# Kernel tuning notes

Hardware: AMD Instinct MI355X
Metric: run time of the kernel (lower is better)

## Reference

```python
"""Hybrid interleaved backbone block for a diffusion / flow-matching generator over latent tokens.

Inputs
  x      (BATCH, SEQ, D_MODEL)      noisy latent tokens on a grid GRID_W wide (row = t // GRID_W, col = t % GRID_W)
  c      (BATCH, D_MODEL)           per-sample conditioning (timestep embedding + pooled condition)
  ctx    (BATCH, CTX_LEN, D_MODEL)  context tokens (plain sequence, no grid, no position)
  c_ctx  (D_MODEL,)                 learned constant modulation vector for context tokens
  plus per-layer weights (leading axis = layer, or = use-count of a mixer type).
Output
  latent stream (BATCH, SEQ, D_MODEL) after DEPTH post-norm layers.

Layer i uses token mixer (i mod 4): 0 bidirectional RG-LRU recurrent block, 1 differential attention,
2 bidirectional chunkwise retention, 3 banded-window grouped-query attention with sink logits; every layer
is followed by a squared-ReLU MLP. Each sub-layer: x <- LayerNorm(alpha * x + gate * f(x * (1 + scale) + shift)).
Context tokens are an un-noised prefix sharing all weights, modulated by c_ctx, reading only context tokens;
latent tokens read all latent and all context tokens.
"""
import math
import jax, jax.numpy as jnp
from jax import lax

D_MODEL = 2048
BATCH = 4
SEQ = 2048
DEPTH = 4

GRID_W = 64
CTX_LEN = 256
N_MIXERS = 4
DEEPNORM_ALPHA = (2 * DEPTH) ** 0.25
DEEPNORM_BETA = (8 * DEPTH) ** -0.25
LN_EPS = 1e-5
ADA_CHUNKS = 6
D_FF = 4 * D_MODEL
BLOCK = 128
ROPE_BASE = 10000.0
NEG_INF = -1e30

LRU_WIDTH = D_MODEL
LRU_BLOCK_W = 256
LRU_BLOCKS = LRU_WIDTH // LRU_BLOCK_W
LRU_CONV_W = 4
LRU_C = 8.0

DIF_HEADS = 16
DIF_DH = 64
DIF_DV = 2 * DIF_DH

RET_HEADS = 8
RET_DK = D_MODEL // RET_HEADS
RET_DV = 2 * RET_DK
RET_CHUNK = 128

SWA_HEADS = 32
SWA_KV_HEADS = 8
SWA_GROUP = SWA_HEADS // SWA_KV_HEADS
SWA_DH = 64
WINDOW = 128

F32 = jnp.float32


def layer_norm(x, g, b):
    xf = x.astype(F32)
    mu = jnp.mean(xf, -1, keepdims=True)
    var = jnp.mean(jnp.square(xf - mu), -1, keepdims=True)
    y = (xf - mu) * lax.rsqrt(var + LN_EPS)
    return (y * g.astype(F32) + b.astype(F32)).astype(x.dtype)


def rms_norm(x, g=None):
    xf = x.astype(F32)
    y = xf * lax.rsqrt(jnp.mean(jnp.square(xf), -1, keepdims=True) + LN_EPS)
    if g is not None:
        y = y * g.astype(F32)
    return y.astype(x.dtype)


def axial_rope_tables(rows, head_dim):
    row = jnp.repeat(jnp.arange(rows, dtype=F32), GRID_W)
    col = jnp.tile(jnp.arange(GRID_W, dtype=F32), rows)
    half = head_dim // 2
    inv_freq = ROPE_BASE ** (-jnp.arange(0, half, 2, dtype=F32) / half)
    ang_r = row[:, None] * inv_freq[None, :]
    ang_c = col[:, None] * inv_freq[None, :]
    ang = jnp.concatenate([ang_r, ang_r, ang_c, ang_c], -1)
    return jnp.cos(ang), jnp.sin(ang)


def apply_rope(x, cos, sin):
    shape = (1, cos.shape[0]) + (1,) * (x.ndim - 3) + (cos.shape[1],)
    x1, x2, x3, x4 = jnp.split(x, 4, axis=-1)
    rot = jnp.concatenate([-x2, x1, -x4, x3], -1)
    return (x * cos.reshape(shape) + rot * sin.reshape(shape)).astype(x.dtype)


def squared_relu_mlp(u, w1, w2):
    return jnp.square(jax.nn.relu(u @ w1)) @ w2


def depthwise_conv_centred(x, w, b):
    k = w.shape[0]
    left = k // 2
    right = k - 1 - left
    y = lax.conv_general_dilated(x, w[:, None, :], (1,), [(left, right)],
                                 dimension_numbers=('NWC', 'WIO', 'NWC'),
                                 feature_group_count=x.shape[-1])
    return y + b


def block_diag(x, w):
    nb, bw, _ = w.shape
    xb = x.reshape(x.shape[:-1] + (nb, bw))
    return jnp.einsum('bsnc,ncd->bsnd', xb, w).reshape(x.shape)


def rglru_coeffs(xc, w_gate, b_gate, lam):
    r = jax.nn.sigmoid((block_diag(xc, w_gate[0]) + b_gate[0]).astype(F32))
    i = jax.nn.sigmoid((block_diag(xc, w_gate[1]) + b_gate[1]).astype(F32))
    log_a = -LRU_C * r * jax.nn.softplus(-lam.astype(F32))
    a = jnp.exp(log_a)
    b = jnp.sqrt(-jnp.expm1(2.0 * log_a)) * (i * xc.astype(F32))
    return a, b


def linear_scan(a, b, h0=None):
    def combine(left, right):
        return left[0] * right[0], right[0] * left[1] + right[1]
    a_cum, h = lax.associative_scan(combine, (a, b), axis=1)
    if h0 is not None:
        h = h + a_cum * h0[:, None, :]
    return h


def rglru_direction(x_c, x_l, w_gate, b_gate, lam, reverse):
    fl = (lambda t: jnp.flip(t, 1)) if reverse else (lambda t: t)
    a_c, b_c = rglru_coeffs(fl(x_c), w_gate, b_gate, lam)
    h_c = linear_scan(a_c, b_c)
    a_l, b_l = rglru_coeffs(fl(x_l), w_gate, b_gate, lam)
    h_l = linear_scan(a_l, b_l, h_c[:, -1])
    return fl(h_c), fl(h_l)


def rglru_mixer(u_lat, u_ctx, w_in, conv_w, conv_b, gate_w, gate_b, lam, w_out, ctx_out):
    def branches(u):
        gate_br, rec_br = jnp.split(u @ w_in, 2, -1)
        return jax.nn.gelu(gate_br), depthwise_conv_centred(rec_br, conv_w, conv_b)
    gate_c, x_c = branches(u_ctx)
    gate_l, x_l = branches(u_lat)
    hc_f, hl_f = rglru_direction(x_c, x_l, gate_w[0], gate_b[0], lam[0], False)
    hc_b, hl_b = rglru_direction(x_c, x_l, gate_w[1], gate_b[1], lam[1], True)
    y_lat = (gate_l * (hl_f + hl_b).astype(gate_l.dtype)) @ w_out
    if not ctx_out:
        return y_lat, None
    y_ctx = (gate_c * (hc_f + hc_b).astype(gate_c.dtype)) @ w_out
    return y_lat, y_ctx


def diff_attention_mixer(u_lat, u_ctx, w_qkv, lam, subln, w_out, cos, sin, layer_idx, ctx_out):
    B, S, _ = u_lat.shape
    scale = DIF_DH ** -0.5
    lam_init = 0.8 - 0.6 * math.exp(-0.3 * layer_idx)
    lam_full = (jnp.exp(jnp.sum(lam[0] * lam[1]).astype(F32))
                - jnp.exp(jnp.sum(lam[2] * lam[3]).astype(F32)) + lam_init)

    def proj(u):
        q, k, v = jnp.split(u @ w_qkv, 3, -1)
        n = u.shape[:2]
        return (q.reshape(n + (DIF_HEADS, 2, DIF_DH)), k.reshape(n + (DIF_HEADS, 2, DIF_DH)),
                v.reshape(n + (DIF_HEADS, DIF_DV)))

    q_l, k_l, v_l = proj(u_lat)
    q_c, k_c, v_c = proj(u_ctx)
    q_l = apply_rope(q_l, cos, sin)
    k_l = apply_rope(k_l, cos, sin)
    k_all = jnp.concatenate([k_l, k_c], 1)
    v_all = jnp.concatenate([v_l, v_c], 1)

    def attend(q, k, v):
        s = jnp.einsum('bqhmd,bkhmd->bhmqk', q, k).astype(F32) * scale
        p = jax.nn.softmax(s, -1)
        attn = p[:, :, 0] - lam_full * p[:, :, 1]
        return jnp.einsum('bhqk,bkhe->bqhe', attn.astype(v.dtype), v)

    def finish(o):
        o = rms_norm(o, subln) * (1.0 - lam_init)
        return o.reshape(o.shape[:2] + (DIF_HEADS * DIF_DV,)) @ w_out

    nb = S // BLOCK
    q_blocks = jnp.moveaxis(q_l.reshape(B, nb, BLOCK, DIF_HEADS, 2, DIF_DH), 1, 0)
    o = lax.map(lambda qb: attend(qb, k_all, v_all), q_blocks)
    y_lat = finish(jnp.moveaxis(o, 0, 1).reshape(B, S, DIF_HEADS, DIF_DV))
    if not ctx_out:
        return y_lat, None
    y_ctx = finish(attend(q_c, k_c, v_c))
    return y_lat, y_ctx


def retention_log_decays():
    log_gf = jnp.log1p(-jnp.exp2(-5.0 - jnp.arange(RET_HEADS, dtype=F32)))
    return log_gf, log_gf[::-1]


def retention_intra(q, k, v, log_gf, log_gb):
    C = q.shape[2]
    idx = jnp.arange(C)
    rel = (idx[:, None] - idx[None, :]).astype(F32)
    lg = jnp.where(rel[None] >= 0, log_gf[:, None, None], log_gb[:, None, None])
    decay = jnp.exp(jnp.abs(rel)[None] * lg)
    s = jnp.einsum('bnihd,bnjhd->bnhij', q, k) * decay
    return jnp.einsum('bnhij,bnjhe->bnihe', s, v)


def retention_inter(q, k, v, log_g, state0=None):
    B, N, C, H, dk = q.shape
    dv = v.shape[-1]
    pos = jnp.arange(C, dtype=F32)[:, None]
    q_dec = jnp.exp((pos + 1.0) * log_g)
    k_dec = jnp.exp((C - 1.0 - pos) * log_g)
    c_dec = jnp.exp(C * log_g)[:, None, None]
    if state0 is None:
        state0 = jnp.zeros((B, H, dk, dv), F32)

    def step(R, xs):
        qc, kc, vc = xs
        out = jnp.einsum('bihd,bhde->bihe', qc * q_dec[:, :, None], R)
        R = c_dec * R + jnp.einsum('bjhd,bjhe->bhde', kc * k_dec[:, :, None], vc)
        return R, out

    R, out = lax.scan(step, state0, (jnp.moveaxis(q, 1, 0), jnp.moveaxis(k, 1, 0), jnp.moveaxis(v, 1, 0)))
    return jnp.moveaxis(out, 0, 1), R


def retention_mixer(u_lat, u_ctx, w_qkvg, w_out, ctx_out):
    log_gf, log_gb = retention_log_decays()

    def proj(u):
        q, k, v, g = jnp.split(u @ w_qkvg, [D_MODEL, 2 * D_MODEL, 2 * D_MODEL + RET_HEADS * RET_DV], -1)
        n = u.shape[:2]
        q = q.reshape(n + (RET_HEADS, RET_DK)).astype(F32) * (RET_DK ** -0.5)
        k = k.reshape(n + (RET_HEADS, RET_DK)).astype(F32)
        v = v.reshape(n + (RET_HEADS, RET_DV)).astype(F32)
        return q, k, v, g

    def chunks(t):
        return t.reshape((t.shape[0], t.shape[1] // RET_CHUNK, RET_CHUNK) + t.shape[2:])

    def unchunk(t):
        return t.reshape((t.shape[0], t.shape[1] * t.shape[2]) + t.shape[3:])

    def rev(t):
        return jnp.flip(t, 1)

    def finish(q, k, v, g, inter_f, inter_b):
        B, S = q.shape[:2]
        o = unchunk(retention_intra(chunks(q), chunks(k), chunks(v), log_gf, log_gb) + inter_f) + rev(unchunk(inter_b))
        o = rms_norm(o).reshape(B, S, RET_HEADS * RET_DV)
        return (jax.nn.silu(g) * o.astype(g.dtype)) @ w_out

    q_c, k_c, v_c, g_c = proj(u_ctx)
    q_l, k_l, v_l, g_l = proj(u_lat)
    inter_cf, s_f = retention_inter(chunks(q_c), chunks(k_c), chunks(v_c), log_gf)
    inter_cb, s_b = retention_inter(chunks(rev(q_c)), chunks(rev(k_c)), chunks(rev(v_c)), log_gb)
    inter_lf, _ = retention_inter(chunks(q_l), chunks(k_l), chunks(v_l), log_gf, s_f)
    inter_lb, _ = retention_inter(chunks(rev(q_l)), chunks(rev(k_l)), chunks(rev(v_l)), log_gb, s_b)
    y_lat = finish(q_l, k_l, v_l, g_l, inter_lf, inter_lb)
    if not ctx_out:
        return y_lat, None
    y_ctx = finish(q_c, k_c, v_c, g_c, inter_cf, inter_cb)
    return y_lat, y_ctx


def window_gqa_mixer(u_lat, u_ctx, w_qkv, sink, w_out, cos, sin, ctx_out):
    B, S, _ = u_lat.shape
    L = u_ctx.shape[1]
    scale = SWA_DH ** -0.5

    def proj(u):
        q, k, v = jnp.split(u @ w_qkv, [SWA_HEADS * SWA_DH, (SWA_HEADS + SWA_KV_HEADS) * SWA_DH], -1)
        n = u.shape[:2]
        return (q.reshape(n + (SWA_KV_HEADS, SWA_GROUP, SWA_DH)), k.reshape(n + (SWA_KV_HEADS, SWA_DH)),
                v.reshape(n + (SWA_KV_HEADS, SWA_DH)))

    q_l, k_l, v_l = proj(u_lat)
    q_c, k_c, v_c = proj(u_ctx)
    q_l = apply_rope(q_l, cos, sin)
    k_l = apply_rope(k_l, cos, sin)
    sink_hg = sink.astype(F32).reshape(SWA_KV_HEADS, SWA_GROUP)

    def softmax_with_sink(s):
        col = jnp.broadcast_to(sink_hg[None, :, :, None, None], s.shape[:-1] + (1,))
        return jax.nn.softmax(jnp.concatenate([s, col], -1), -1)[..., :-1]

    span = BLOCK + 2 * WINDOW
    k_pad = jnp.pad(k_l, ((0, 0), (WINDOW, WINDOW), (0, 0), (0, 0)))
    v_pad = jnp.pad(v_l, ((0, 0), (WINDOW, WINDOW), (0, 0), (0, 0)))
    rel = (jnp.arange(span)[None, :] - WINDOW) - jnp.arange(BLOCK)[:, None]
    band = jnp.abs(rel) <= WINDOW

    def block(n):
        start = n * BLOCK
        qb = lax.dynamic_slice_in_dim(q_l, start, BLOCK, 1)
        kb = lax.dynamic_slice_in_dim(k_pad, start, span, 1)
        vb = lax.dynamic_slice_in_dim(v_pad, start, span, 1)
        kpos = start - WINDOW + jnp.arange(span)
        valid = band & ((kpos >= 0) & (kpos < S))[None, :]
        s_win = jnp.where(valid, jnp.einsum('bqhgd,bshd->bhgqs', qb, kb).astype(F32) * scale, NEG_INF)
        s_ctx = jnp.einsum('bqhgd,bchd->bhgqc', qb, k_c).astype(F32) * scale
        p = softmax_with_sink(jnp.concatenate([s_win, s_ctx], -1)).astype(vb.dtype)
        return (jnp.einsum('bhgqs,bshd->bqhgd', p[..., :span], vb)
                + jnp.einsum('bhgqc,bchd->bqhgd', p[..., span:], v_c))

    o = lax.map(block, jnp.arange(S // BLOCK))
    y_lat = jnp.moveaxis(o, 0, 1).reshape(B, S, SWA_HEADS * SWA_DH) @ w_out
    if not ctx_out:
        return y_lat, None
    s_cc = jnp.einsum('bqhgd,bchd->bhgqc', q_c, k_c).astype(F32) * scale
    o_c = jnp.einsum('bhgqc,bchd->bqhgd', softmax_with_sink(s_cc).astype(v_c.dtype), v_c)
    y_ctx = o_c.reshape(B, L, SWA_HEADS * SWA_DH) @ w_out
    return y_lat, y_ctx


def setup_inputs(seed: int = 0) -> dict:
    key = jax.random.key(seed)
    ks = iter(jax.random.split(key, 32))
    D = D_MODEL

    def nrm(shape, scale):
        return jax.random.normal(next(ks), shape, F32) * scale

    def uses(kind):
        return len(range(kind, DEPTH, N_MIXERS))

    def lru_lambda_init(shape):
        a = jax.random.uniform(next(ks), shape, F32, 0.9, 0.999) ** (1.0 / LRU_C)
        return jnp.log(a) - jnp.log1p(-a)

    nA, nB, nC, nD = uses(0), uses(1), uses(2), uses(3)
    beta = DEEPNORM_BETA
    inputs = {}
    inputs['x'] = nrm((BATCH, SEQ, D), 1.0)
    inputs['c'] = nrm((BATCH, D), 1.0)
    inputs['ctx'] = nrm((BATCH, CTX_LEN, D), 1.0)
    inputs['c_ctx'] = nrm((D,), 1.0)
    inputs['ada_w'] = nrm((DEPTH, D, ADA_CHUNKS * D), 0.5 * D ** -0.5)
    inputs['ada_b'] = nrm((DEPTH, ADA_CHUNKS * D), 0.02)
    inputs['ln_g'] = 1.0 + nrm((DEPTH, 2, D), 0.02)
    inputs['ln_b'] = nrm((DEPTH, 2, D), 0.02)
    inputs['mlp_w1'] = nrm((DEPTH, D, D_FF), D ** -0.5)
    inputs['mlp_w2'] = nrm((DEPTH, D_FF, D), beta * D_FF ** -0.5)
    inputs['lru_w_in'] = nrm((nA, D, 2 * LRU_WIDTH), D ** -0.5)
    inputs['lru_conv_w'] = nrm((nA, LRU_CONV_W, LRU_WIDTH), LRU_CONV_W ** -0.5)
    inputs['lru_conv_b'] = nrm((nA, LRU_WIDTH), 0.02)
    inputs['lru_gate_w'] = nrm((nA, 2, 2, LRU_BLOCKS, LRU_BLOCK_W, LRU_BLOCK_W), LRU_BLOCK_W ** -0.5)
    inputs['lru_gate_b'] = nrm((nA, 2, 2, LRU_WIDTH), 0.02)
    inputs['lru_lambda'] = lru_lambda_init((nA, 2, LRU_WIDTH))
    inputs['lru_w_out'] = nrm((nA, LRU_WIDTH, D), beta * LRU_WIDTH ** -0.5)
    inputs['dif_w_qkv'] = nrm((nB, D, 3 * DIF_HEADS * DIF_DV), D ** -0.5)
    inputs['dif_lambda'] = nrm((nB, 4, DIF_DH), 0.1)
    inputs['dif_subln'] = 1.0 + nrm((nB, DIF_DV), 0.02)
    inputs['dif_w_out'] = nrm((nB, DIF_HEADS * DIF_DV, D), beta * (DIF_HEADS * DIF_DV) ** -0.5)
    inputs['ret_w_qkvg'] = nrm((nC, D, 2 * D + 2 * RET_HEADS * RET_DV), D ** -0.5)
    inputs['ret_w_out'] = nrm((nC, RET_HEADS * RET_DV, D), beta * (RET_HEADS * RET_DV) ** -0.5)
    inputs['swa_w_qkv'] = nrm((nD, D, (SWA_HEADS + 2 * SWA_KV_HEADS) * SWA_DH), D ** -0.5)
    inputs['swa_sink'] = nrm((nD, SWA_HEADS), 0.5)
    inputs['swa_w_out'] = nrm((nD, SWA_HEADS * SWA_DH, D), beta * (SWA_HEADS * SWA_DH) ** -0.5)
    return inputs


def reference(x, c, ctx, c_ctx, ada_w, ada_b, ln_g, ln_b, mlp_w1, mlp_w2,
              lru_w_in, lru_conv_w, lru_conv_b, lru_gate_w, lru_gate_b, lru_lambda, lru_w_out,
              dif_w_qkv, dif_lambda, dif_subln, dif_w_out,
              ret_w_qkvg, ret_w_out,
              swa_w_qkv, swa_sink, swa_w_out):
    ROWS = x.shape[1] // GRID_W
    cos_d, sin_d = axial_rope_tables(ROWS, DIF_DH)
    cos_w, sin_w = axial_rope_tables(ROWS, SWA_DH)
    h = x
    hc = ctx
    for i in range(DEPTH):
        kind, j = i % N_MIXERS, i // N_MIXERS
        ctx_out = i < DEPTH - 1
        m = jax.nn.silu(c) @ ada_w[i] + ada_b[i]
        mc = jax.nn.silu(c_ctx) @ ada_w[i] + ada_b[i]
        sh1, sc1, g1, sh2, sc2, g2 = jnp.split(m[:, None, :], ADA_CHUNKS, -1)
        csh1, csc1, cg1, csh2, csc2, cg2 = jnp.split(mc, ADA_CHUNKS, -1)
        u_l = h * (1 + sc1) + sh1
        u_c = hc * (1 + csc1) + csh1
        if kind == 0:
            y_l, y_c = rglru_mixer(u_l, u_c, lru_w_in[j], lru_conv_w[j], lru_conv_b[j], lru_gate_w[j],
                                   lru_gate_b[j], lru_lambda[j], lru_w_out[j], ctx_out)
        elif kind == 1:
            y_l, y_c = diff_attention_mixer(u_l, u_c, dif_w_qkv[j], dif_lambda[j], dif_subln[j], dif_w_out[j],
                                            cos_d, sin_d, i, ctx_out)
        elif kind == 2:
            y_l, y_c = retention_mixer(u_l, u_c, ret_w_qkvg[j], ret_w_out[j], ctx_out)
        else:
            y_l, y_c = window_gqa_mixer(u_l, u_c, swa_w_qkv[j], swa_sink[j], swa_w_out[j], cos_w, sin_w, ctx_out)
        h = layer_norm(DEEPNORM_ALPHA * h + g1 * y_l, ln_g[i, 0], ln_b[i, 0])
        f_l = squared_relu_mlp(h * (1 + sc2) + sh2, mlp_w1[i], mlp_w2[i])
        h = layer_norm(DEEPNORM_ALPHA * h + g2 * f_l, ln_g[i, 1], ln_b[i, 1])
        if ctx_out:
            hc = layer_norm(DEEPNORM_ALPHA * hc + cg1 * y_c, ln_g[i, 0], ln_b[i, 0])
            f_c = squared_relu_mlp(hc * (1 + csc2) + csh2, mlp_w1[i], mlp_w2[i])
            hc = layer_norm(DEEPNORM_ALPHA * hc + cg2 * f_c, ln_g[i, 1], ln_b[i, 1])
    return h
```

## Files before the change

### kernel.hip

```cpp
#include <hip/hip_runtime.h>
#include <cstdio>
#include <cstdint>

#ifndef MK_MULTI
#define MK_MULTI 0
#endif

#define LAS __attribute__((address_space(3)))
#define GAS __attribute__((address_space(1)))
typedef unsigned short bf16_t;
typedef short bf16x8 __attribute__((ext_vector_type(8)));
typedef float f32x4 __attribute__((ext_vector_type(4)));
typedef float f32x2 __attribute__((ext_vector_type(2)));
typedef float f32x16 __attribute__((ext_vector_type(16)));
typedef unsigned u32x4 __attribute__((ext_vector_type(4)));
typedef unsigned u32x2 __attribute__((ext_vector_type(2)));

constexpr int D = 2048, NB = 4, SEQ = 2048, CTX = 256, DEPTH = 4, FF = 8192;
constexpr int RL = NB * SEQ, RC = NB * CTX, R = RL + RC;
constexpr int NTOK = SEQ + CTX;
constexpr float LN_EPS = 1e-5f;
constexpr float ALPHA = 1.681792830507429f;
constexpr float LOG2E = 1.4426950408889634f;
constexpr int MODW = 6 * D;

constexpr size_t MiB = (size_t)1 << 20;
constexpr size_t WS_CTL = 0, CTL_BYTES = 1 * MiB;
constexpr size_t WS_MOD = 1 * MiB;
constexpr size_t WS_SP = 2 * MiB;
constexpr size_t WS_PART = 3 * MiB;
constexpr size_t WS_W = 11 * MiB;
constexpr size_t W_LRU_IN = WS_W, W_LRU_G = WS_W + 16 * MiB, W_LRU_OUT = WS_W + 20 * MiB, W_DIF_QKV = WS_W + 28 * MiB, W_DIF_OUT = WS_W + 52 * MiB,
                 W_RET_QKVG = WS_W + 60 * MiB, W_RET_OUT = WS_W + 108 * MiB, W_SWA_QKV = WS_W + 124 * MiB, W_SWA_OUT = WS_W + 136 * MiB,
                 W_MLP1 = WS_W + 144 * MiB, W_MLP2 = WS_W + 272 * MiB;
constexpr size_t WS_H = 411 * MiB, WS_T = 483 * MiB, WS_U = 555 * MiB, WS_X = 591 * MiB;
constexpr size_t X_ACT = WS_X;
constexpr size_t X_PC = WS_X + 36 * MiB, X_HL = WS_X + 144 * MiB, X_CIN = WS_X + 508 * MiB;
constexpr size_t X_GG = WS_X, X_REC = WS_X + 36 * MiB, X_XCB = WS_X + 108 * MiB, X_XCF = WS_X + 144 * MiB, X_AB = WS_X + 216 * MiB, X_BB = WS_X + 360 * MiB,
                 X_CARRY = WS_X + 504 * MiB, X_YIN = WS_X + 512 * MiB;
constexpr size_t X_Q1 = WS_X, X_K1 = WS_X + 36 * MiB, X_VT1 = WS_X + 72 * MiB, X_OD = WS_X + 108 * MiB, X_DO = WS_X + 252 * MiB;
constexpr size_t X_Q2 = WS_X, X_K2 = WS_X + 36 * MiB, X_KTF = WS_X + 72 * MiB, X_KTB = WS_X + 108 * MiB, X_A3 = WS_X + 144 * MiB, X_B3 = WS_X + 252 * MiB,
                 X_KVT = WS_X + 468 * MiB, X_O2 = X_KVT, X_RO = WS_X, X_SG = WS_T;
constexpr size_t X_Q3 = WS_X, X_K3 = WS_X + 36 * MiB, X_VT3 = WS_X + 48 * MiB, X_AO = WS_X + 60 * MiB;
constexpr size_t X_PARTK = WS_X + 160 * MiB;
constexpr size_t WS_END = WS_X + 756 * MiB;

__device__ __forceinline__ unsigned cvt_pk_bf16(float lo, float hi) { unsigned r; asm volatile("v_cvt_pk_bf16_f32 %0, %1, %2" : "=v"(r) : "v"(lo), "v"(hi)); return r; }
__device__ __forceinline__ bf16_t f2bf(float x) { return (bf16_t)(cvt_pk_bf16(x, 0.f) & 0xffffu); }
__device__ __forceinline__ u32x2 pk4(f32x4 v) { u32x2 w; w.x = cvt_pk_bf16(v[0], v[1]); w.y = cvt_pk_bf16(v[2], v[3]); return w; }
__device__ __forceinline__ float bf2f(bf16_t u) { return __uint_as_float(((unsigned)u) << 16); }
__device__ __forceinline__ float ex2(float x) { return __builtin_amdgcn_exp2f(x); }
__device__ __forceinline__ float rcpf(float x) { return __builtin_amdgcn_rcpf(x); }
__device__ __forceinline__ float sigmoidf(float x) { return rcpf(1.f + ex2(-x * LOG2E)); }
__device__ __forceinline__ float siluf(float x) { return x * sigmoidf(x); }
__device__ __forceinline__ float gelu_tanh(float x) { const float z = 0.7978845608028654f * (x + 0.044715f * x * x * x); return x * rcpf(1.f + ex2(-2.f * LOG2E * z)); }
__device__ __forceinline__ int mod_row(int row) { return row < RL ? (row >> 11) : 4; }
__device__ __forceinline__ float wave_sum(float v) {
#pragma unroll
    for (int o = 1; o < 64; o <<= 1) v += __shfl_xor(v, o);
    return v;
}
__device__ __forceinline__ float ret_log2g(int h) {
    const float x = ex2(-5.f - (float)h);
    const float s = x * (1.f + x * (0.5f + x * (1.f / 3.f + x * (0.25f + x * (0.2f + x * (1.f / 6.f + x * (1.f / 7.f)))))));
    return -s * LOG2E;
}

namespace pg8 {
constexpr int BM = 256, BK = 64, HALF = 128, HTB = HALF * BK * 2, STAGE_BYTES = 8 * HTB, NXCD = 8, WGM = 8;
__host__ __device__ __forceinline__ int lds_byte(int r, int c) { const int st = (r >> 4) * 2 + (c >> 5), rr = r & 15, cc = c & 31, ob = rr * 64 + cc * 2; return st * 1024 + (ob ^ (((ob >> 9) & 1) << 5)); }
__host__ __device__ __forceinline__ void stage_rc(int b, int& Rr, int& C) { const int st = b / 1024, sb = b % 1024, swz = sb ^ (((sb >> 9) & 1) << 5); Rr = (st >> 1) * 16 + swz / 64; C = (st & 1) * 32 + (swz % 64) / 2; }

struct Unit { const char* a; const char* b; int pm, pn, nt, aux; };

template <class Map> struct Order {
    int nM, nN, nwg, G, c, nt; Map map;
    __device__ __forceinline__ void init(int nM_, int nN_, int G_, int c_, int K_, const Map& m) { nM = nM_; nN = nN_; nwg = nM_ * nN_; G = G_; c = c_; nt = K_ / BK; map = m; }
    __device__ __forceinline__ bool next(int i, Unit& u) const {
        const long Lx = (long)i * G + c; if (Lx >= nwg) return false;
        int wgid = (int)Lx; { const int q = nwg / NXCD, r = nwg % NXCD, xcd = wgid % NXCD, off = wgid / NXCD; wgid = (xcd < r ? xcd * (q + 1) : r * (q + 1) + (xcd - r) * q) + off; }
        const int nig = WGM * nN, gid = wgid / nig, fm = gid * WGM, gsz = (nM - fm) < WGM ? (nM - fm) : WGM;
        u.pm = fm + ((wgid % nig) % gsz); u.pn = (wgid % nig) / gsz; u.nt = nt; u.aux = 0; map(u); return true;
    }
};

template <class Epi, class Sched, bool ALIGN_EPI>
__device__ __forceinline__ void gemm_phase(LAS unsigned char* lds, const int tid, const int K, const int lda, const int ldb, const Sched& S, const Epi& E) {
    const int wid = __builtin_amdgcn_readfirstlane(tid >> 6), lane = tid & 63, wr = wid >> 2, wc = wid & 3, fr = lane & 15, fq = lane >> 4;
    unsigned voffA[2], voffB[2];
#pragma unroll
    for (int i = 0; i < 2; ++i) { int Rr, C; stage_rc(tid * 16 + i * 8192, Rr, C); voffA[i] = (unsigned)(Rr * lda + C) * 2u; voffB[i] = (unsigned)(Rr * ldb + C) * 2u; }
    const size_t kstep = (size_t)(BK * 2);
    const size_t hstepA = (size_t)HALF * lda * 2, hstepB = (size_t)HALF * ldb * 2;
    const unsigned ldsw = (unsigned)wid * 1024u;
    const int aoff = lds_byte(wr * 64 + fr, fq * 8), boff = lds_byte(wc * 32 + fr, fq * 8);
#define PG8_SA(b, h) (((b) * 2 + (h)) * HTB)
#define PG8_SB(b, h) ((4 + (b) * 2 + (h)) * HTB)
#define PG8_STAGE(bufoff, gbase, voff) do { _Pragma("unroll") for (int _i = 0; _i < 2; ++_i) \
        __builtin_amdgcn_global_load_lds((const unsigned*)((const char*)(gbase) + (voff)[_i]), (LAS unsigned*)(lds + (bufoff) + ldsw + _i * 8192), 16, 0, 0); } while (0)
#define PG8_LDA(dst, b, h) do { _Pragma("unroll") for (int m = 0; m < 4; ++m) _Pragma("unroll") for (int k = 0; k < 2; ++k) dst[m][k] = *(const LAS bf16x8*)(lds + PG8_SA(b, h) + aoff + m * 2048 + k * 1024); } while (0)
#define PG8_LDB(dst, b, h) do { _Pragma("unroll") for (int n = 0; n < 2; ++n) _Pragma("unroll") for (int k = 0; k < 2; ++k) dst[n][k] = *(const LAS bf16x8*)(lds + PG8_SB(b, h) + boff + n * 2048 + k * 1024); } while (0)
#define PG8_MMA(ai, bj, At, Bt) do { __builtin_amdgcn_s_setprio(1); _Pragma("unroll") for (int m = 0; m < 4; ++m) _Pragma("unroll") for (int n = 0; n < 2; ++n) _Pragma("unroll") for (int k = 0; k < 2; ++k) \
        acc[ai][bj][m][n] = __builtin_amdgcn_mfma_f32_16x16x32_bf16(Bt[n][k], At[m][k], acc[ai][bj][m][n], 0, 0, 0); __builtin_amdgcn_s_setprio(0); } while (0)
#define PG8_WAIT_V(n) asm volatile("s_waitcnt vmcnt(" #n ")" ::: "memory")
#define PG8_WAIT_L(n) asm volatile("s_waitcnt lgkmcnt(" #n ")" ::: "memory")
#define PG8_BAR __builtin_amdgcn_s_barrier()
#define PG8_SCHED __builtin_amdgcn_sched_barrier(0)
    Unit cur, nxt; int ui = 0;
    if (!S.next(0, cur)) return;
    f32x4 acc[2][2][4][2];
#pragma unroll
    for (int a = 0; a < 2; ++a)
#pragma unroll
        for (int b = 0; b < 2; ++b)
#pragma unroll
            for (int m = 0; m < 4; ++m)
#pragma unroll
                for (int n = 0; n < 2; ++n) acc[a][b][m][n] = (f32x4){0.f, 0.f, 0.f, 0.f};
    bf16x8 At[4][2], B0[2][2], B1[2][2];
    const char* cA = cur.a; const char* cB = cur.b;
    PG8_STAGE(PG8_SB(0, 0), cB, voffB); PG8_STAGE(PG8_SB(0, 1), cB + hstepB, voffB); PG8_STAGE(PG8_SA(0, 0), cA, voffA); PG8_STAGE(PG8_SA(0, 1), cA + hstepA, voffA);
    if (wr == 1) PG8_BAR;
    PG8_WAIT_V(2); PG8_BAR;
    PG8_STAGE(PG8_SB(1, 0), cB + kstep, voffB); PG8_STAGE(PG8_SA(1, 0), cA + kstep, voffA); PG8_STAGE(PG8_SB(1, 1), cB + hstepB + kstep, voffB);
    PG8_WAIT_V(6); PG8_BAR;
#pragma unroll 1
    for (;;) {
        const bool has_next = S.next(ui + 1, nxt);
        const char* nA = has_next ? nxt.a : cA; const char* nB = has_next ? nxt.b : cB; const int nt = cur.nt;
#pragma unroll 1
        for (int t = 0; t < nt; t += 2) {
            const bool last = (t == nt - 2);
            const char* a1 = cA + (size_t)(t + 1) * kstep;
            const char* a2 = last ? nA : cA + (size_t)(t + 2) * kstep; const char* b2 = last ? nB : cB + (size_t)(t + 2) * kstep;
            const char* a3 = a2 + kstep; const char* b3 = b2 + kstep;
            PG8_LDB(B0, 0, 0); PG8_LDB(B1, 0, 1); PG8_SCHED; PG8_LDA(At, 0, 0); PG8_STAGE(PG8_SA(1, 1), a1 + hstepA, voffA);
            PG8_WAIT_V(8); PG8_WAIT_L(0); PG8_BAR; PG8_MMA(0, 0, At, B0); PG8_MMA(0, 1, At, B1); PG8_BAR; PG8_SCHED;
            PG8_LDA(At, 0, 1); PG8_STAGE(PG8_SB(0, 0), b2, voffB); PG8_STAGE(PG8_SB(0, 1), b2 + hstepB, voffB); PG8_STAGE(PG8_SA(0, 0), a2, voffA);
            PG8_WAIT_V(8); PG8_WAIT_L(0); PG8_BAR; PG8_MMA(1, 0, At, B0); PG8_MMA(1, 1, At, B1); PG8_BAR; PG8_SCHED;
            PG8_LDB(B0, 1, 0); PG8_LDB(B1, 1, 1); PG8_SCHED; PG8_LDA(At, 1, 0); PG8_STAGE(PG8_SA(0, 1), a2 + hstepA, voffA);
            PG8_WAIT_V(8); PG8_WAIT_L(0); PG8_BAR; PG8_MMA(0, 0, At, B0); PG8_MMA(0, 1, At, B1); PG8_BAR; PG8_SCHED;
            PG8_LDA(At, 1, 1); PG8_STAGE(PG8_SB(1, 0), b3, voffB); PG8_STAGE(PG8_SB(1, 1), b3 + hstepB, voffB); PG8_STAGE(PG8_SA(1, 0), a3, voffA);
            PG8_WAIT_V(8); PG8_WAIT_L(0); PG8_BAR; PG8_MMA(1, 0, At, B0); PG8_MMA(1, 1, At, B1); PG8_BAR; PG8_SCHED;
        }
        if constexpr (ALIGN_EPI) { if (wr == 0) PG8_BAR; }
        { int efr = fr, efq = fq, ewr = wr, ewc = wc; asm volatile("" : "+v"(efr), "+v"(efq), "+s"(ewr), "+s"(ewc));
          E(acc, cur, ewr, ewc, efr, efq); }
        if (!has_next) break;
#pragma unroll
        for (int a = 0; a < 2; ++a)
#pragma unroll
            for (int b = 0; b < 2; ++b)
#pragma unroll
                for (int m = 0; m < 4; ++m)
#pragma unroll
                    for (int n = 0; n < 2; ++n) acc[a][b][m][n] = (f32x4){0.f, 0.f, 0.f, 0.f};
        cur = nxt; cA = nA; cB = nB; ++ui;
        if constexpr (ALIGN_EPI) { if (wr == 1) PG8_BAR; }
    }
    PG8_WAIT_V(0);
    if constexpr (!ALIGN_EPI) { if (wr == 0) PG8_BAR; }
    PG8_BAR;
#undef PG8_SA
#undef PG8_SB
#undef PG8_STAGE
#undef PG8_LDA
#undef PG8_LDB
#undef PG8_MMA
#undef PG8_WAIT_V
#undef PG8_WAIT_L
#undef PG8_BAR
#undef PG8_SCHED
}
}
using pg8::Unit;
typedef f32x4 Acc[2][2][4][2];
#define EPI_ROWS(ai, m) _Pragma("unroll") for (int ai = 0; ai < 2; ++ai) _Pragma("unroll") for (int m = 0; m < 4; ++m)
#define EPI_COLS(bj, n) _Pragma("unroll") for (int bj = 0; bj < 2; ++bj) _Pragma("unroll") for (int n = 0; n < 2; ++n)

struct MapPlain { const char* A; const char* B; size_t astep, bstep;
    __device__ __forceinline__ void operator()(Unit& u) const { u.a = A + (size_t)u.pm * astep; u.b = B + (size_t)u.pn * bstep; } };
struct MapLruGate { const char* XC; const char* WG;
    __device__ __forceinline__ void operator()(Unit& u) const { const int blk = (u.pn >> 1) & 7; u.a = XC + ((size_t)u.pm * 256 * D + blk * 256) * 2; u.b = WG + (size_t)u.pn * 256 * 256 * 2; } };
struct MapRetS { const char* Q; const char* Kk;
    __device__ __forceinline__ void operator()(Unit& u) const { const size_t o = ((size_t)u.pm * 256 * D + u.pn * 256) * 2; u.a = Q + o; u.b = Kk + o; } };
struct MapRetKV { const char* B3; const char* KTf; const char* KTb;
    __device__ __forceinline__ void operator()(Unit& u) const { const int half = u.pn & 1, dir = (u.pn >> 1) & 1, h = u.pn >> 2; const size_t ph = (size_t)u.pm * 8 + h;
        u.a = B3 + ((ph * 512 + half * 256) * 768 + 512) * 2; u.b = (dir ? KTb : KTf) + ph * 256 * 256 * 2; } };
struct MapRetOut { const char* A3; const char* B3;
    __device__ __forceinline__ void operator()(Unit& u) const { const int half = u.pn & 1, h = u.pn >> 1; const size_t ph = (size_t)u.pm * 8 + h;
        u.a = A3 + ((size_t)u.pm * 256 * 8 + h) * 768 * 2; u.b = B3 + (ph * 512 + half * 256) * 768 * 2; } };

struct OrderResid {
    const char* A; const char* W; int K, nfullM, nsplitM, G, c;
    __device__ __forceinline__ bool next(int i, Unit& u) const {
        const int L = i * G + c, nfull = nfullM * 8;
        if (L < nfull) { int wgid = L; { const int q = nfull / 8, xcd = wgid % 8, off = wgid / 8; wgid = xcd * q + off; }
            const int nig = 8 * 8, gid = wgid / nig, fm = gid * 8; u.pm = fm + ((wgid % nig) % 8); u.pn = (wgid % nig) / 8; u.nt = K / 64; u.aux = 0;
            u.a = A + (size_t)u.pm * 256 * K * 2; u.b = W + (size_t)u.pn * 256 * K * 2; return true; }
        const int s = L - nfull; if (s >= nsplitM * 64) return false;
        const int xcd = s & 7, j = s >> 3, combo = (xcd * nsplitM * 8) / 8 + (j >> 3), pn = j & 7, cp = combo >> 3, ks = combo & 7;
        u.pm = nfullM + cp; u.pn = pn; u.nt = K / 512; u.aux = 1 + ks;
        u.a = A + ((size_t)u.pm * 256 * K + ks * (K / 8)) * 2; u.b = W + ((size_t)pn * 256 * K + ks * (K / 8)) * 2; return true;
    }
};
struct EpiResid {
    const float* H; float* T; const float* gate; float* PARTK;
    __device__ __forceinline__ void operator()(const Acc& acc, const Unit& u, int wr, int wc, int fr, int fq) const {
        if (u.aux == 0) {
            EPI_ROWS(ai, m) { const int row = u.pm * 256 + ai * 128 + wr * 64 + m * 16 + fr; const float* gp = gate + (size_t)mod_row(row) * MODW;
                EPI_COLS(bj, n) { const int col = u.pn * 256 + bj * 128 + wc * 32 + n * 16 + fq * 4; const size_t o = (size_t)row * D + col;
                    const f32x4 h = *(const f32x4*)(H + o), g = *(const f32x4*)(gp + col); *(f32x4*)(T + o) = h * ALPHA + g * acc[ai][bj][m][n]; }
                asm volatile("" ::: "memory"); }
        } else {
            float* pb = PARTK + (size_t)(u.aux - 1) * RC * D;
            EPI_ROWS(ai, m) { const int row = u.pm * 256 + ai * 128 + wr * 64 + m * 16 + fr - RL;
                EPI_COLS(bj, n) { const int col = u.pn * 256 + bj * 128 + wc * 32 + n * 16 + fq * 4; *(f32x4*)(pb + (size_t)row * D + col) = acc[ai][bj][m][n]; } }
        }
    }
};
struct EpiMlpUp {
    bf16_t* O;
    __device__ __forceinline__ void operator()(const Acc& acc, const Unit& u, int wr, int wc, int fr, int fq) const {
        EPI_ROWS(ai, m) { const int row = u.pm * 256 + ai * 128 + wr * 64 + m * 16 + fr;
            EPI_COLS(bj, n) { const int col = u.pn * 256 + bj * 128 + wc * 32 + n * 16 + fq * 4; f32x4 v = acc[ai][bj][m][n];
#pragma unroll
                for (int j = 0; j < 4; ++j) { const float r = fmaxf(v[j], 0.f); v[j] = r * r; }
                *(u32x2*)(O + (size_t)row * FF + col) = pk4(v); } }
    }
};
struct EpiLruIn {
    bf16_t* GG; float* REC;
    __device__ __forceinline__ void operator()(const Acc& acc, const Unit& u, int wr, int wc, int fr, int fq) const {
        const bool isg = u.pn < 8;
        EPI_ROWS(ai, m) { const int row = u.pm * 256 + ai * 128 + wr * 64 + m * 16 + fr;
            EPI_COLS(bj, n) { const int col = (u.pn & 7) * 256 + bj * 128 + wc * 32 + n * 16 + fq * 4; f32x4 v = acc[ai][bj][m][n];
                if (isg) {
#pragma unroll
                    for (int j = 0; j < 4; ++j) v[j] = gelu_tanh(v[j]);
                    *(u32x2*)(GG + (size_t)row * D + col) = pk4(v);
                } else *(f32x4*)(REC + (size_t)row * D + col) = v; } }
    }
};
struct EpiLruGate {
    const float* XCF; const float* gb; const float* SP; float* AB; float* BB;
    __device__ __forceinline__ void operator()(const Acc& acc, const Unit& u, int wr, int wc, int fr, int fq) const {
        const int half = u.pn & 1, blk = (u.pn >> 1) & 7, dir = u.pn >> 4;
        EPI_ROWS(ai, m) { const int row = u.pm * 256 + ai * 128 + wr * 64 + m * 16 + fr;
#pragma unroll
            for (int n = 0; n < 2; ++n) { const int ch = blk * 256 + half * 128 + wc * 32 + n * 16 + fq * 4;
                const f32x4 br = *(const f32x4*)(gb + (dir * 2 + 0) * D + ch), bi = *(const f32x4*)(gb + (dir * 2 + 1) * D + ch), sp = *(const f32x4*)(SP + dir * D + ch);
                const f32x4 xc = *(const f32x4*)(XCF + (size_t)row * D + ch); const f32x4 rp = acc[ai][0][m][n] + br, ip = acc[ai][1][m][n] + bi; f32x4 av, bv;
#pragma unroll
                for (int j = 0; j < 4; ++j) { const float r = sigmoidf(rp[j]), ig = sigmoidf(ip[j]); const float la = sp[j] * r; const float a = ex2(la * LOG2E); const float y = 2.f * la;
                    const float om_p = -(y * (1.f + y * (0.5f + y * (1.f / 6.f + y * (1.f / 24.f + y * (1.f / 120.f)))))), om_e = 1.f - ex2(y * LOG2E); const float om = (y > -0.1f) ? om_p : om_e;
                    av[j] = a; bv[j] = sqrtf(fmaxf(om, 0.f)) * ig * xc[j]; }
                const size_t o = ((size_t)dir * R + row) * D + ch; *(f32x4*)(AB + o) = av; *(f32x4*)(BB + o) = bv; }
            asm volatile("" ::: "memory"); }
    }
};
struct EpiQKV {
    bf16_t* Q; bf16_t* K; bf16_t* VT; int kcols, vshift, vheads;
    __device__ __forceinline__ void operator()(const Acc& acc, const Unit& u, int wr, int wc, int fr, int fq) const {
        const int col0 = u.pn * 256; const int type = col0 < D ? 0 : (col0 < D + kcols ? 1 : 2);
        if (type < 2) {
            float revf[4];
#pragma unroll
            for (int j = 0; j < 4; ++j) revf[j] = ex2(-(float)(fq * 4 + j) * (13.287712379549449f / 16.f)) * 0.15915494309189535f;
            const float qs = type == 0 ? 0.125f * LOG2E : 1.f;
            EPI_ROWS(ai, m) { const int row = u.pm * 256 + ai * 128 + wr * 64 + m * 16 + fr; const bool lat = row < RL; const int t = row & (SEQ - 1);
                const float pos = (wc & 1) ? (float)(t & 63) : (float)(t >> 6);
                float cs[4], sn[4];
#pragma unroll
                for (int j = 0; j < 4; ++j) { const float rv = pos * revf[j]; cs[j] = lat ? __builtin_amdgcn_cosf(rv) : 1.f; sn[j] = lat ? __builtin_amdgcn_sinf(rv) : 0.f; }
#pragma unroll
                for (int bj = 0; bj < 2; ++bj) { const f32x4 x0 = acc[ai][bj][m][0], x1 = acc[ai][bj][m][1]; f32x4 y0, y1;
#pragma unroll
                    for (int j = 0; j < 4; ++j) { y0[j] = (x0[j] * cs[j] - x1[j] * sn[j]) * qs; y1[j] = (x1[j] * cs[j] + x0[j] * sn[j]) * qs; }
                    const int col = col0 + bj * 128 + wc * 32 + fq * 4;
                    if (type == 0) { bf16_t* p = Q + (size_t)row * D + col; *(u32x2*)p = pk4(y0); *(u32x2*)(p + 16) = pk4(y1); }
                    else { bf16_t* p = K + (size_t)row * kcols + (col - D); *(u32x2*)p = pk4(y0); *(u32x2*)(p + 16) = pk4(y1); } } }
        } else {
            EPI_ROWS(ai, m) { const int row = u.pm * 256 + ai * 128 + wr * 64 + m * 16 + fr; const bool lat = row < RL;
                const int b = lat ? (row >> 11) : ((row - RL) >> 8), tk = lat ? (row & (SEQ - 1)) : (SEQ + ((row - RL) & (CTX - 1)));
                EPI_COLS(bj, n) { const int vc = col0 - D - kcols + bj * 128 + wc * 32 + n * 16 + fq * 4; const int hh = vc >> vshift, e = vc & ((1 << vshift) - 1);
                    bf16_t* p = VT + ((size_t)(b * vheads + hh) * (1 << vshift) + e) * NTOK + tk; const f32x4 v = acc[ai][bj][m][n];
#pragma unroll
                    for (int j = 0; j < 4; ++j) p[(size_t)j * NTOK] = f2bf(v[j]); } }
        }
    }
};
struct EpiRetQKVG {
    bf16_t* Q2; bf16_t* K2; bf16_t* KTf; bf16_t* KTb; bf16_t* A3; bf16_t* B3; bf16_t* SG;
    __device__ __forceinline__ void operator()(const Acc& acc, const Unit& u, int wr, int wc, int fr, int fq) const {
        const int pn = u.pn;
        if (pn < 8) { const int h = pn; const float lgf = ret_log2g(h), lgb = ret_log2g(7 - h);
            EPI_ROWS(ai, m) { const int pos = ai * 128 + wr * 64 + m * 16 + fr; const int row = u.pm * 256 + pos; const float df = ex2((float)(pos + 1) * lgf), db = ex2((float)(256 - pos) * lgb);
                EPI_COLS(bj, n) { const int d = bj * 128 + wc * 32 + n * 16 + fq * 4; const f32x4 q = acc[ai][bj][m][n] * 0.0625f;
                    *(u32x2*)(Q2 + (size_t)row * D + h * 256 + d) = pk4(q); bf16_t* ap = A3 + ((size_t)row * 8 + h) * 768 + d;
                    *(u32x2*)ap = pk4(q * df); *(u32x2*)(ap + 256) = pk4(q * db); } }
        } else if (pn < 16) { const int h = pn - 8; const float lgf = ret_log2g(h), lgb = ret_log2g(7 - h);
            EPI_ROWS(ai, m) { const int pos = ai * 128 + wr * 64 + m * 16 + fr; const int row = u.pm * 256 + pos; const float df = ex2((float)(255 - pos) * lgf), db = ex2((float)pos * lgb);
                EPI_COLS(bj, n) { const int d = bj * 128 + wc * 32 + n * 16 + fq * 4; const f32x4 k = acc[ai][bj][m][n];
                    *(u32x2*)(K2 + (size_t)row * D + h * 256 + d) = pk4(k); const size_t to = (((size_t)u.pm * 8 + h) * 256 + d) * 256 + pos;
#pragma unroll
                    for (int j = 0; j < 4; ++j) { KTf[to + j * 256] = f2bf(k[j] * df); KTb[to + j * 256] = f2bf(k[j] * db); } } }
        } else if (pn < 32) { const int h = (pn - 16) >> 1, half = (pn - 16) & 1;
            EPI_ROWS(ai, m) { const int pos = ai * 128 + wr * 64 + m * 16 + fr;
                EPI_COLS(bj, n) { const int e = half * 256 + bj * 128 + wc * 32 + n * 16 + fq * 4; const f32x4 v = acc[ai][bj][m][n];
                    bf16_t* p = B3 + (((size_t)u.pm * 8 + h) * 512 + e) * 768 + 512 + pos;
#pragma unroll
                    for (int j = 0; j < 4; ++j) p[j * 768] = f2bf(v[j]); } }
        } else {
            EPI_ROWS(ai, m) { const int row = u.pm * 256 + ai * 128 + wr * 64 + m * 16 + fr;
                EPI_COLS(bj, n) { const int col = (pn - 32) * 256 + bj * 128 + wc * 32 + n * 16 + fq * 4; f32x4 v = acc[ai][bj][m][n];
#pragma unroll
                    for (int j = 0; j < 4; ++j) v[j] = siluf(v[j]);
                    *(u32x2*)(SG + (size_t)row * 4096 + col) = pk4(v); } }
        }
    }
};
struct EpiRetS {
    bf16_t* A3;
    __device__ __forceinline__ void operator()(const Acc& acc, const Unit& u, int wr, int wc, int fr, int fq) const {
        const int h = u.pn; const float lgf = ret_log2g(h), lgb = ret_log2g(7 - h);
        EPI_ROWS(ai, m) { const int i = ai * 128 + wr * 64 + m * 16 + fr; const int row = u.pm * 256 + i;
            EPI_COLS(bj, n) { const int j0 = bj * 128 + wc * 32 + n * 16 + fq * 4; f32x4 v = acc[ai][bj][m][n];
#pragma unroll
                for (int j = 0; j < 4; ++j) { const int rel = i - (j0 + j); v[j] *= rel >= 0 ? ex2((float)rel * lgf) : ex2((float)(-rel) * lgb); }
                *(u32x2*)(A3 + ((size_t)row * 8 + h) * 768 + 512 + j0) = pk4(v); } }
    }
};
struct EpiRetKV {
    float* KVT;
    __device__ __forceinline__ void operator()(const Acc& acc, const Unit& u, int wr, int wc, int fr, int fq) const {
        const int half = u.pn & 1, hd = u.pn >> 1;
        float* base = KVT + (((size_t)u.pm * 16 + hd) * 512 + half * 256) * 256;
        EPI_ROWS(ai, m) { const int r = ai * 128 + wr * 64 + m * 16 + fr;
            EPI_COLS(bj, n) { const int c = bj * 128 + wc * 32 + n * 16 + fq * 4; *(f32x4*)(base + (size_t)r * 256 + c) = acc[ai][bj][m][n]; } }
    }
};
struct EpiRetOut {
    float* O2;
    __device__ __forceinline__ void operator()(const Acc& acc, const Unit& u, int wr, int wc, int fr, int fq) const {
        EPI_ROWS(ai, m) { const int row = u.pm * 256 + ai * 128 + wr * 64 + m * 16 + fr;
            EPI_COLS(bj, n) { const int c = u.pn * 256 + bj * 128 + wc * 32 + n * 16 + fq * 4; *(f32x4*)(O2 + (size_t)row * 4096 + c) = acc[ai][bj][m][n]; } }
    }
};

template <int DV, bool OUTBF>
__device__ __forceinline__ void attn_unit(LAS unsigned char* lds, const int tid, const bf16_t* q, int ldq, const bf16_t* k0, const bf16_t* k1, int ldk,
                                          const bf16_t* vt0, const bf16_t* vt1, int ldvt, int nt0, int nt1, bool band, int qpos0, int kpos0,
                                          bool has_sink, float sink_l2, void* o, int ldo) {
    constexpr int KT_BYTES = 64 * 144, VT_BYTES = DV * 136, BUF = KT_BYTES + VT_BYTES, NV = DV / 64, NDV = DV / 32;
    const int lane = tid & 63, w = tid >> 6, c32 = lane & 31, hi = lane >> 5, srow = tid >> 3, sch = tid & 7;
    bf16x8 qf[4];
#pragma unroll
    for (int ks = 0; ks < 4; ++ks) qf[ks] = *(const bf16x8*)(q + (size_t)(32 * w + c32) * ldq + ks * 16 + hi * 8);
    f32x16 oacc[NDV];
#pragma unroll
    for (int i = 0; i < NDV; ++i)
#pragma unroll
        for (int r = 0; r < 16; ++r) oacc[i][r] = 0.f;
    float m_run = -1e30f, l_run = 0.f;
    const int ntile = nt0 + nt1;
    u32x4 kreg, vreg[NV];
    { const bf16_t* kp = nt0 > 0 ? k0 : k1; const bf16_t* vp = nt0 > 0 ? vt0 : vt1;
      kreg = *(const u32x4*)(kp + (size_t)srow * ldk + sch * 8);
#pragma unroll
      for (int i = 0; i < NV; ++i) vreg[i] = *(const u32x4*)(vp + (size_t)(srow + 64 * i) * ldvt + sch * 8); }
#pragma unroll 1
    for (int t = 0; t < ntile; ++t) {
        LAS unsigned char* kb = lds + (t & 1) * BUF; LAS unsigned char* vb = kb + KT_BYTES;
        *(LAS u32x4*)(kb + srow * 144 + sch * 16) = kreg;
#pragma unroll
        for (int i = 0; i < NV; ++i) { LAS unsigned char* p = vb + (srow + 64 * i) * 136 + sch * 16; *(LAS u32x2*)p = (u32x2){vreg[i].x, vreg[i].y}; *(LAS u32x2*)(p + 8) = (u32x2){vreg[i].z, vreg[i].w}; }
        __syncthreads();
        if (t + 1 < ntile) { const int t1 = t + 1; const bf16_t* kp = t1 < nt0 ? k0 + (size_t)(t1 * 64) * ldk : k1 + (size_t)((t1 - nt0) * 64) * ldk;
            const bf16_t* vp = t1 < nt0 ? vt0 + t1 * 64 : vt1 + (t1 - nt0) * 64;
            kreg = *(const u32x4*)(kp + (size_t)srow * ldk + sch * 8);
#pragma unroll
            for (int i = 0; i < NV; ++i) vreg[i] = *(const u32x4*)(vp + (size_t)(srow + 64 * i) * ldvt + sch * 8); }
        f32x16 sacc[2];
#pragma unroll
        for (int a = 0; a < 2; ++a) {
#pragma unroll
            for (int r = 0; r < 16; ++r) sacc[a][r] = 0.f;
#pragma unroll
            for (int ks = 0; ks < 4; ++ks) { const bf16x8 kf = *(const LAS bf16x8*)(kb + (32 * a + c32) * 144 + ks * 32 + hi * 16); sacc[a] = __builtin_amdgcn_mfma_f32_32x32x16_bf16(kf, qf[ks], sacc[a], 0, 0, 0); }
        }
        if (band && t < nt0) { const int qp = qpos0 + 32 * w + c32;
#pragma unroll
            for (int a = 0; a < 2; ++a)
#pragma unroll
                for (int r = 0; r < 16; ++r) { const int kp = kpos0 + t * 64 + 32 * a + (r & 3) + 8 * (r >> 2) + 4 * hi; const int dlt = kp - qp; if (dlt > 128 || dlt < -128) sacc[a][r] = -INFINITY; } }
        float mx = -INFINITY;
#pragma unroll
        for (int a = 0; a < 2; ++a)
#pragma unroll
            for (int r = 0; r < 16; ++r) mx = fmaxf(mx, sacc[a][r]);
        mx = fmaxf(mx, __shfl_xor(mx, 32));
        const float mnew = fmaxf(m_run, mx), alpha = ex2(m_run - mnew); m_run = mnew;
        float ls = 0.f;
#pragma unroll
        for (int a = 0; a < 2; ++a)
#pragma unroll
            for (int r = 0; r < 16; ++r) { const float p = ex2(sacc[a][r] - mnew); sacc[a][r] = p; ls += p; }
        l_run = l_run * alpha + ls;
#pragma unroll
        for (int i = 0; i < NDV; ++i)
#pragma unroll
            for (int r = 0; r < 16; ++r) oacc[i][r] *= alpha;
        bf16x8 pf[4];
#pragma unroll
        for (int a = 0; a < 2; ++a)
#pragma unroll
            for (int jj = 0; jj < 2; ++jj) { u32x4 wv; wv.x = cvt_pk_bf16(sacc[a][8 * jj + 0], sacc[a][8 * jj + 1]); wv.y = cvt_pk_bf16(sacc[a][8 * jj + 2], sacc[a][8 * jj + 3]);
                wv.z = cvt_pk_bf16(sacc[a][8 * jj + 4], sacc[a][8 * jj + 5]); wv.w = cvt_pk_bf16(sacc[a][8 * jj + 6], sacc[a][8 * jj + 7]); pf[2 * a + jj] = __builtin_bit_cast(bf16x8, wv); }
#pragma unroll
        for (int i = 0; i < NDV; ++i)
#pragma unroll
            for (int j = 0; j < 4; ++j) { const LAS unsigned char* p = vb + (32 * i + c32) * 136 + (16 * j + 4 * hi) * 2; const u32x2 lo = *(const LAS u32x2*)p, hh = *(const LAS u32x2*)(p + 16);
                const u32x4 wv = (u32x4){lo.x, lo.y, hh.x, hh.y}; oacc[i] = __builtin_amdgcn_mfma_f32_32x32x16_bf16(__builtin_bit_cast(bf16x8, wv), pf[j], oacc[i], 0, 0, 0); }
    }
    float lt = l_run + __shfl_xor(l_run, 32);
    if (has_sink) lt += ex2(sink_l2 - m_run);
    const float inv = 1.f / lt;
    const int row = 32 * w + c32;
#pragma unroll
    for (int i = 0; i < NDV; ++i)
#pragma unroll
        for (int g = 0; g < 4; ++g) { const int col = 32 * i + 8 * g + 4 * hi; const f32x4 v = (f32x4){oacc[i][4 * g], oacc[i][4 * g + 1], oacc[i][4 * g + 2], oacc[i][4 * g + 3]} * inv;
            if (OUTBF) *(u32x2*)((bf16_t*)o + (size_t)row * ldo + col) = pk4(v); else *(f32x4*)((float*)o + (size_t)row * ldo + col) = v; }
    __syncthreads();
}

#define XB_TMO      128
#define XB_XCNT(j)  (256  + 64 * (j))
#define XB_XSUB(j)  (1280 + 64 * (j))
#define XB_XGEN(j)  (2304 + 64 * (j))
#define XB_TOP      3328
#define XB_TOPGEN   3392
#define XCD_BAR_WORDS 3456
#define XB_SPIN_CAP (1u << 18)
__device__ __forceinline__ unsigned xb_ld(unsigned* p)              { return __hip_atomic_load(p, __ATOMIC_RELAXED, __HIP_MEMORY_SCOPE_AGENT); }
__device__ __forceinline__ unsigned xb_add(unsigned* p, unsigned v) { return __hip_atomic_fetch_add(p, v, __ATOMIC_RELAXED, __HIP_MEMORY_SCOPE_AGENT); }
__device__ __forceinline__ unsigned xb_xcc_id() { return (unsigned)__builtin_amdgcn_s_getreg((3 << 11) | 20) & 0xFu; }
#define XB_SPIN(cond, bar) do { unsigned _sp = 0; while (cond) { __builtin_amdgcn_s_sleep(1); \
    if ((++_sp & 255u) == 0u) { if (xb_ld(&(bar)[XB_TMO])) break; if (_sp > XB_SPIN_CAP) { atomicAdd(&(bar)[XB_TMO], 1u); break; } } } } while (0)
struct XcdBarrier { unsigned* bar; unsigned x; volatile LAS unsigned* st; };
__device__ __forceinline__ XcdBarrier xcd_barrier_post(unsigned* bar, volatile LAS unsigned* st) {
    XcdBarrier b; b.bar = bar; b.x = xb_xcc_id(); b.st = st;
    if (threadIdx.x == 0) (void)xb_add(&bar[XB_XCNT(b.x)], 1u);
    return b;
}
__device__ __forceinline__ void xcd_barrier_complete(unsigned* bar, unsigned x, unsigned& nloc, unsigned& nx) {
    const unsigned G = gridDim.x * gridDim.y * gridDim.z;
    unsigned sum, cnt, mine, sp = 0u;
    for (;;) {
        sum = 0u; cnt = 0u; mine = 0u;
#pragma unroll
        for (unsigned j = 0; j < 16; ++j) { const unsigned c = xb_ld(&bar[XB_XCNT(j)]); sum += c; cnt += (c > 0u) ? 1u : 0u; mine = (j == x) ? c : mine; }
        if (sum == G) break;
        __builtin_amdgcn_s_sleep(1);
        if ((++sp & 255u) == 0u) { if (xb_ld(&bar[XB_TMO])) break; if (sp > XB_SPIN_CAP) { atomicAdd(&bar[XB_TMO], 1u); break; } }
    }
    nloc = mine > 0u ? mine : 1u; nx = cnt > 0u ? cnt : 1u;
}
__device__ __forceinline__ void xcd_barrier(const XcdBarrier& b) {
    asm volatile("s_waitcnt vmcnt(0)" ::: "memory");
    __syncthreads();
    if (threadIdx.x == 0) {
        unsigned* bar = b.bar;
        __builtin_amdgcn_s_waitcnt(0);
        unsigned nloc = b.st[0], nx = b.st[1];
        if (nloc == 0u) { xcd_barrier_complete(bar, b.x, nloc, nx); b.st[0] = nloc; b.st[1] = nx; }
        const unsigned old = xb_add(&bar[XB_XSUB(b.x)], 1u);
        const unsigned gen = old / nloc;
        if (old + 1u == (gen + 1u) * nloc) {
            __builtin_amdgcn_fence(__ATOMIC_RELEASE, "agent");
            asm volatile("s_waitcnt vmcnt(0)" ::: "memory");
            const unsigned og = xb_add(&bar[XB_TOP], 1u);
            const unsigned tg = og / nx;
            if (og + 1u == (tg + 1u) * nx) xb_add(&bar[XB_TOPGEN], 1u);
            else XB_SPIN(xb_ld(&bar[XB_TOPGEN]) == tg, bar);
            __builtin_amdgcn_fence(__ATOMIC_ACQUIRE, "agent");
            xb_add(&bar[XB_XGEN(b.x)], 1u);
            asm volatile("s_waitcnt vmcnt(0)" ::: "memory");
        } else {
            XB_SPIN(xb_ld(&bar[XB_XGEN(b.x)]) == gen, bar);
            __builtin_amdgcn_fence(__ATOMIC_ACQUIRE, "agent");
            asm volatile("s_waitcnt vmcnt(0)" ::: "memory");
        }
    }
    __syncthreads();
}

constexpr int NWAVES = 8, NTHR = 512;
constexpr int RING_BYTES = 131072, MISC_OFF = RING_BYTES + 320, LDS_BYTES = 147456;
constexpr int CW_BAR = 4096;
constexpr int NPHASE = 3 + 12 * DEPTH;

struct Args { const float* in[26]; float* out; unsigned char* ws; int ph_lo, ph_hi; };
enum { I_X = 0, I_C, I_CTX, I_CCTX, I_ADAW, I_ADAB, I_LNG, I_LNB, I_W1, I_W2, I_LIN, I_LCW, I_LCB, I_LGW, I_LGB, I_LLAM, I_LOUT, I_DQKV, I_DLAM, I_DSUB, I_DOUT, I_RQKVG, I_ROUT, I_SQKV, I_SSINK, I_SOUT };

__device__ __forceinline__ unsigned pk2(float lo, float hi) { return cvt_pk_bf16(lo, hi); }
__device__ __forceinline__ void tr_item(const float* W, int ldw, bf16_t* WT, int ldt, int k0, int n0, LAS float* scr, int lane) {
#pragma unroll 8
    for (int i = 0; i < 32; ++i) { const int kk = 2 * i + (lane >> 5); scr[kk * 33 + (lane & 31)] = W[(size_t)(k0 + kk) * ldw + n0 + (lane & 31)]; }
    asm volatile("s_waitcnt lgkmcnt(0)" ::: "memory");
    const int c = lane & 7;
#pragma unroll
    for (int j = 0; j < 4; ++j) { const int n = (lane >> 3) + 8 * j; const LAS float* s = scr + (8 * c) * 33 + n;
        u32x4 o; o.x = pk2(s[0 * 33], s[1 * 33]); o.y = pk2(s[2 * 33], s[3 * 33]); o.z = pk2(s[4 * 33], s[5 * 33]); o.w = pk2(s[6 * 33], s[7 * 33]);
        *(u32x4*)(WT + (size_t)(n0 + n) * ldt + k0 + 8 * c) = o; }
    asm volatile("s_waitcnt lgkmcnt(0)" ::: "memory");
}
__device__ __forceinline__ void tr_job(const float* W, int K, int N, bf16_t* WT, LAS float* scr, int lane, int gw, int NGW, int& base) {
    const int nblk = N / 32, nitems = (K / 64) * nblk;
    for (int it = ((gw - base) % NGW + NGW) % NGW; it < nitems; it += NGW) tr_item(W, N, WT, K, 64 * (it / nblk), 32 * (it % nblk), scr, lane);
    base += nitems;
}

__device__ __forceinline__ unsigned char* launder_ptr(unsigned char* p) { unsigned long long w = (unsigned long long)p; unsigned l = (unsigned)w, h = (unsigned)(w >> 32);
    asm volatile("" : "+v"(l), "+v"(h)); l = __builtin_amdgcn_readfirstlane(l); h = __builtin_amdgcn_readfirstlane(h); return (unsigned char*)(((unsigned long long)h << 32) | l); }
__device__ __forceinline__ const float* input_ptr(const Args& a, int k) { asm volatile("" : "+v"(k)); k = __builtin_amdgcn_readfirstlane(k); return a.in[k]; }
#define PHFN __device__ __forceinline__
PHFN void ph_lru_in(LAS unsigned char* lds, const int tid, unsigned char* ws, int G, int bid) {
    pg8::Order<MapPlain> S; S.init(R / 256, 16, G, bid, D, MapPlain{(const char*)(ws + WS_U), (const char*)(ws + W_LRU_IN), (size_t)256 * D * 2, (size_t)256 * D * 2});
    EpiLruIn E{(bf16_t*)(ws + X_GG), (float*)(ws + X_REC)};
    pg8::gemm_phase<EpiLruIn, pg8::Order<MapPlain>, true>(lds, tid, D, D, D, S, E);
}
PHFN void ph_lru_gate(LAS unsigned char* lds, const int tid, unsigned char* ws, const float* gb, int G, int bid) {
    pg8::Order<MapLruGate> S; S.init(R / 256, 32, G, bid, 256, MapLruGate{(const char*)(ws + X_XCB), (const char*)(ws + W_LRU_G)});
    EpiLruGate E{(const float*)(ws + X_XCF), gb, (const float*)(ws + WS_SP), (float*)(ws + X_AB), (float*)(ws + X_BB)};
    pg8::gemm_phase<EpiLruGate, pg8::Order<MapLruGate>, true>(lds, tid, 256, D, 256, S, E);
}
PHFN void ph_qkv(LAS unsigned char* lds, const int tid, unsigned char* ws, int swa, int G, int bid) {
    pg8::Order<MapPlain> S; S.init(R / 256, swa ? 12 : 24, G, bid, D, MapPlain{(const char*)(ws + WS_U), (const char*)(ws + (swa ? W_SWA_QKV : W_DIF_QKV)), (size_t)256 * D * 2, (size_t)256 * D * 2});
    EpiQKV E{(bf16_t*)(ws + X_Q1), (bf16_t*)(ws + X_K1), (bf16_t*)(ws + (swa ? X_VT3 : X_VT1)), swa ? 512 : 2048, swa ? 6 : 7, swa ? 8 : 16};
    pg8::gemm_phase<EpiQKV, pg8::Order<MapPlain>, true>(lds, tid, D, D, D, S, E);
}
PHFN void ph_ret_qkvg(LAS unsigned char* lds, const int tid, unsigned char* ws, int G, int bid) {
    pg8::Order<MapPlain> S; S.init(R / 256, 48, G, bid, D, MapPlain{(const char*)(ws + WS_U), (const char*)(ws + W_RET_QKVG), (size_t)256 * D * 2, (size_t)256 * D * 2});
    EpiRetQKVG E{(bf16_t*)(ws + X_Q2), (bf16_t*)(ws + X_K2), (bf16_t*)(ws + X_KTF), (bf16_t*)(ws + X_KTB), (bf16_t*)(ws + X_A3), (bf16_t*)(ws + X_B3), (bf16_t*)(ws + X_SG)};
    pg8::gemm_phase<EpiRetQKVG, pg8::Order<MapPlain>, true>(lds, tid, D, D, D, S, E);
}
PHFN void ph_ret_s(LAS unsigned char* lds, const int tid, unsigned char* ws, int G, int bid) {
    pg8::Order<MapRetS> S; S.init(R / 256, 8, G, bid, 256, MapRetS{(const char*)(ws + X_Q2), (const char*)(ws + X_K2)});
    EpiRetS E{(bf16_t*)(ws + X_A3)};
    pg8::gemm_phase<EpiRetS, pg8::Order<MapRetS>, true>(lds, tid, 256, D, D, S, E);
}
PHFN void ph_ret_kv(LAS unsigned char* lds, const int tid, unsigned char* ws, int G, int bid) {
    pg8::Order<MapRetKV> S; S.init(R / 256, 32, G, bid, 256, MapRetKV{(const char*)(ws + X_B3), (const char*)(ws + X_KTF), (const char*)(ws + X_KTB)});
    EpiRetKV E{(float*)(ws + X_KVT)};
    pg8::gemm_phase<EpiRetKV, pg8::Order<MapRetKV>, true>(lds, tid, 256, 768, 256, S, E);
}
PHFN void ph_ret_out(LAS unsigned char* lds, const int tid, unsigned char* ws, int G, int bid) {
    pg8::Order<MapRetOut> S; S.init(R / 256, 16, G, bid, 768, MapRetOut{(const char*)(ws + X_A3), (const char*)(ws + X_B3)});
    EpiRetOut E{(float*)(ws + X_O2)};
    pg8::gemm_phase<EpiRetOut, pg8::Order<MapRetOut>, true>(lds, tid, 768, 8 * 768, 768, S, E);
}
template <int K> PHFN void ph_resid(LAS unsigned char* lds, const int tid, unsigned char* ws, const bf16_t* A, const bf16_t* W, int nrows, const float* gate, int G, int bid) {
    OrderResid S{(const char*)A, (const char*)W, K, RL / 256, (nrows - RL) / 256, G, bid};
    EpiResid E{(const float*)(ws + WS_H), (float*)(ws + WS_T), gate, (float*)(ws + X_PARTK)};
    pg8::gemm_phase<EpiResid, OrderResid, true>(lds, tid, K, K, K, S, E);
}
PHFN void ph_up(LAS unsigned char* lds, const int tid, unsigned char* ws, int layer, int nrows, int G, int bid) {
    pg8::Order<MapPlain> S; S.init(nrows / 256, FF / 256, G, bid, D, MapPlain{(const char*)(ws + WS_U), (const char*)(ws + W_MLP1) + (size_t)layer * D * FF * 2, (size_t)256 * D * 2, (size_t)256 * D * 2});
    EpiMlpUp E{(bf16_t*)(ws + X_ACT)};
    pg8::gemm_phase<EpiMlpUp, pg8::Order<MapPlain>, true>(lds, tid, D, D, D, S, E);
}
PHFN void ph_attn_dif(LAS unsigned char* lds, const int tid, unsigned char* ws, int G, int bid) {
    const bf16_t* Q1 = (const bf16_t*)(ws + X_Q1); const bf16_t* K1 = (const bf16_t*)(ws + X_K1); const bf16_t* VT1 = (const bf16_t*)(ws + X_VT1); float* OD = (float*)(ws + X_OD);
#pragma unroll 1
    for (int u = bid; u < 1152; u += G) {
        int b, h, mm, qrow, nt0;
        if (u < 1024) { const int qb = u & 7; mm = (u >> 3) & 1; h = (u >> 4) & 15; b = u >> 8; qrow = b * SEQ + qb * 256; nt0 = 32; }
        else { const int v = u - 1024; mm = v & 1; h = (v >> 1) & 15; b = v >> 5; qrow = RL + b * CTX; nt0 = 0; }
        const int hc = h * 128 + mm * 64;
        const bf16_t* vt = VT1 + ((size_t)(b * 16 + h) * 128) * NTOK;
        attn_unit<128, false>(lds, tid, Q1 + (size_t)qrow * D + hc, D, K1 + (size_t)(b * SEQ) * D + hc, K1 + (size_t)(RL + b * CTX) * D + hc, D,
                              vt, vt + SEQ, NTOK, nt0, 4, false, 0, 0, false, 0.f, OD + (size_t)mm * R * D + (size_t)qrow * D + h * 128, D);
    }
}
PHFN void ph_attn_swa(LAS unsigned char* lds, const int tid, unsigned char* ws, const float* sink, int G, int bid) {
    const bf16_t* Q3 = (const bf16_t*)(ws + X_Q3); const bf16_t* K3 = (const bf16_t*)(ws + X_K3); const bf16_t* VT3 = (const bf16_t*)(ws + X_VT3); bf16_t* AO = (bf16_t*)(ws + X_AO);
#pragma unroll 1
    for (int u = bid; u < 1024; u += G) {
        const int qb = u & 7, hq = (u >> 3) & 31, b = u >> 8, kvh = hq >> 2; const int qrow = b * SEQ + qb * 256;
        const int klo = qb * 256 - 128 < 0 ? 0 : qb * 256 - 128, khi = qb * 256 + 384 > SEQ ? SEQ : qb * 256 + 384;
        const bf16_t* vt = VT3 + ((size_t)(b * 8 + kvh) * 64) * NTOK;
        attn_unit<64, true>(lds, tid, Q3 + (size_t)qrow * D + hq * 64, D, K3 + (size_t)(b * SEQ + klo) * 512 + kvh * 64, K3 + (size_t)(RL + b * CTX) * 512 + kvh * 64, 512,
                            vt + klo, vt + SEQ, NTOK, (khi - klo) / 64, 4, true, qb * 256, klo, true, sink[hq] * LOG2E, AO + (size_t)qrow * D + hq * 64, D);
    }
}


__device__ __forceinline__ int phase_group(int ph) {
    if (ph < 1) return 0; if (ph < 3) return 1;
    const int layer = (ph - 3) / 12, k = (ph - 3) % 12;
    if (k == 7) return 14; if (k == 8 || k == 11) return 15; if (k == 9) return 16; if (k == 10) return 17;
    if (layer == 0) return k == 0 ? 2 : (k == 2 ? 4 : 3);
    if (layer == 1) return 5 + k;
    if (layer == 2) return k == 0 ? 8 : (k <= 2 ? 9 : (k == 4 ? 11 : 10));
    return 12 + k;
}
#ifdef DUP_GROUP
#define REPLOOP(k) _Pragma("unroll 1") for (int rep_ = 0, nrep_ = (phase_group(k) == DUP_GROUP ? 2 : 1); rep_ < nrep_; ++rep_)
#define NBAR (DUP_GROUP == 18 ? 2 : 1)
#else
#define REPLOOP(k)
#define NBAR 1
#endif
__global__ void __launch_bounds__(NTHR, 2) fwd(Args args) {
    extern __shared__ __attribute__((aligned(16))) unsigned char lds_raw[];
    LAS unsigned char* lds = (LAS unsigned char*)lds_raw;
    for (int u = threadIdx.x; u < (LDS_BYTES - RING_BYTES) / 4; u += NTHR) ((LAS unsigned*)(lds + RING_BYTES))[u] = 0u;
    __syncthreads();
    (void)xcd_barrier_post((unsigned*)(args.ws + WS_CTL) + CW_BAR, (volatile LAS unsigned*)(lds + MISC_OFF) + 8);
#ifdef PH_TEST
    const int lo = PH_TEST, hi = PH_TEST + 1;
#else
    const int lo = args.ph_lo, hi = args.ph_hi;
#endif
#define IN(k) (lo <= (k) && (k) < hi)
#define PH_BEGIN() int tid = threadIdx.x, bid = blockIdx.x, G = gridDim.x; unsigned char* ws = launder_ptr(args.ws); \
    asm volatile("" : "+v"(tid), "+v"(bid), "+v"(G)); bid = __builtin_amdgcn_readfirstlane(bid); G = __builtin_amdgcn_readfirstlane(G); \
    const int lane = tid & 63, wave = __builtin_amdgcn_readfirstlane(tid >> 6); \
    const int gw = bid * NWAVES + wave, NGW = G * NWAVES; const size_t gtid = (size_t)bid * NTHR + tid, NGT = (size_t)G * NTHR; \
    (void)lane; (void)wave; (void)gw; (void)NGW; (void)gtid; (void)NGT; \
    float* MOD = (float*)(ws + WS_MOD); float* SP = (float*)(ws + WS_SP); float* PART = (float*)(ws + WS_PART); \
    float* Hs = (float*)(ws + WS_H); float* Ts = (float*)(ws + WS_T); bf16_t* Us = (bf16_t*)(ws + WS_U); \
    (void)MOD; (void)SP; (void)PART; (void)Hs; (void)Ts; (void)Us;
#define INP(k) input_ptr(args, (k))
#define SEAM(k) do { if ((k) + 1 < hi) { unsigned char* wsb = launder_ptr(args.ws); XcdBarrier bar; bar.bar = (unsigned*)(wsb + WS_CTL) + CW_BAR; bar.x = xb_xcc_id(); \
    bar.st = (volatile LAS unsigned*)(lds + MISC_OFF) + 8; for (int nb_ = 0; nb_ < NBAR; ++nb_) xcd_barrier(bar); } } while (0)

    if (IN(0)) { REPLOOP(0) { PH_BEGIN();
        LAS float* sl = (LAS float*)(lds + 81920);
        for (int i = tid; i < 5 * D; i += NTHR) { const int r = i >> 11, k = i & (D - 1); const float v = r < 4 ? INP(I_C)[r * D + k] : INP(I_CCTX)[k]; sl[i] = siluf(v); }
        __syncthreads();
        for (int task = gw; task < 4 * 8 * 48; task += NGW) {
            const int cc = task % 48, ks = (task / 48) & 7, l = task / 384; const int n0 = cc * 256 + lane * 4;
            const float* wp = INP(I_ADAW) + ((size_t)l * D + ks * 256) * MODW + n0;
            f32x4 a0 = {0, 0, 0, 0}, a1 = a0, a2 = a0, a3 = a0, a4 = a0;
#pragma unroll 8
            for (int k = 0; k < 256; ++k) { const f32x4 wv = *(const f32x4*)(wp + (size_t)k * MODW); const int kk = ks * 256 + k;
                a0 += wv * sl[kk]; a1 += wv * sl[D + kk]; a2 += wv * sl[2 * D + kk]; a3 += wv * sl[3 * D + kk]; a4 += wv * sl[4 * D + kk]; }
            float* pp = PART + ((size_t)(ks * 4 + l) * 5) * MODW + n0;
            *(f32x4*)(pp) = a0; *(f32x4*)(pp + MODW) = a1; *(f32x4*)(pp + 2 * MODW) = a2; *(f32x4*)(pp + 3 * MODW) = a3; *(f32x4*)(pp + 4 * MODW) = a4;
        }
        LAS float* scr = (LAS float*)(lds + wave * 8448);
        int base = 0;
        tr_job(INP(I_LIN), D, 4096, (bf16_t*)(ws + W_LRU_IN), scr, lane, gw, NGW, base);
        {
            const int nitems = 64 * 16;
            for (int it = ((gw - base) % NGW + NGW) % NGW; it < nitems; it += NGW) { const int sb = it >> 4, kb = (it >> 2) & 3, nb = it & 3;
                const int half = sb & 1, blk = (sb >> 1) & 7, g = (sb >> 4) & 1, dir = sb >> 5;
                const float* src = INP(I_LGW) + (size_t)(((dir * 2 + g) * 8 + blk)) * 65536 + half * 128;
                bf16_t* dst = (bf16_t*)(ws + W_LRU_G) + ((size_t)(((dir * 8 + blk) * 2 + half) * 256 + g * 128)) * 256;
                tr_item(src, 256, dst, 256, 64 * kb, 32 * nb, scr, lane); }
            base += nitems;
        }
        tr_job(INP(I_LOUT), D, D, (bf16_t*)(ws + W_LRU_OUT), scr, lane, gw, NGW, base);
        tr_job(INP(I_DQKV), D, 6144, (bf16_t*)(ws + W_DIF_QKV), scr, lane, gw, NGW, base);
        tr_job(INP(I_DOUT), D, D, (bf16_t*)(ws + W_DIF_OUT), scr, lane, gw, NGW, base);
        tr_job(INP(I_RQKVG), D, 12288, (bf16_t*)(ws + W_RET_QKVG), scr, lane, gw, NGW, base);
        tr_job(INP(I_ROUT), 4096, D, (bf16_t*)(ws + W_RET_OUT), scr, lane, gw, NGW, base);
        tr_job(INP(I_SQKV), D, 3072, (bf16_t*)(ws + W_SWA_QKV), scr, lane, gw, NGW, base);
        tr_job(INP(I_SOUT), D, D, (bf16_t*)(ws + W_SWA_OUT), scr, lane, gw, NGW, base);
#pragma unroll 1
        for (int l = 0; l < DEPTH; ++l) {
            tr_job(INP(I_W1) + (size_t)l * D * FF, D, FF, (bf16_t*)(ws + W_MLP1) + (size_t)l * D * FF, scr, lane, gw, NGW, base);
            tr_job(INP(I_W2) + (size_t)l * D * FF, FF, D, (bf16_t*)(ws + W_MLP2) + (size_t)l * D * FF, scr, lane, gw, NGW, base);
        }
        __syncthreads();
        } SEAM(0);
    }
    if (IN(1)) { REPLOOP(1) { PH_BEGIN();
        for (size_t i = gtid; i < (size_t)4 * 5 * MODW; i += NGT) { const int n = (int)(i % MODW); const int l = (int)(i / (5 * MODW));
            float s = INP(I_ADAB)[l * MODW + n];
#pragma unroll
            for (int ks = 0; ks < 8; ++ks) s += PART[(size_t)ks * 4 * 5 * MODW + i];
            MOD[i] = s; }
        for (size_t i = gtid; i < 2 * D; i += NGT) { const float lam = INP(I_LLAM)[i]; const float x = ex2(-lam * LOG2E);
            const float sp = x < 0.05f ? x * (1.f + x * (-0.5f + x * (1.f / 3.f + x * (-0.25f + x * (0.2f - x * (1.f / 6.f)))))) : logf(1.f + x);
            SP[i] = -8.f * sp; }
        } SEAM(1);
    }
    if (IN(2)) { REPLOOP(2) { PH_BEGIN();
        for (size_t i = gtid; i < (size_t)R * (D / 4); i += NGT) { const int row = (int)(i >> 9), c4 = (int)(i & 511) * 4;
            const f32x4 v = row < RL ? *(const f32x4*)(INP(I_X) + (size_t)row * D + c4) : *(const f32x4*)(INP(I_CTX) + (size_t)(row - RL) * D + c4);
            const float* mp = MOD + (size_t)mod_row(row) * MODW; const f32x4 sh = *(const f32x4*)(mp + c4), sc = *(const f32x4*)(mp + D + c4);
            *(f32x4*)(Hs + (size_t)row * D + c4) = v; *(u32x2*)(Us + (size_t)row * D + c4) = pk4(v * (sc + 1.f) + sh); }
        } SEAM(2);
    }

#pragma unroll 1
    for (int layer = 0; layer < DEPTH; ++layer) {
        const int Lb = 3 + 12 * layer;
        const int nrows = layer == DEPTH - 1 ? RL : R;
#define LAYER_VARS() const float* modl = MOD + (size_t)layer * 5 * MODW; (void)modl; \
        const bf16_t* YIN = (const bf16_t*)(ws + (layer == 0 ? X_YIN : layer == 1 ? X_DO : layer == 2 ? X_RO : X_AO)); (void)YIN; \
        const bf16_t* WOUT = (const bf16_t*)(ws + (layer == 0 ? W_LRU_OUT : layer == 1 ? W_DIF_OUT : layer == 2 ? W_RET_OUT : W_SWA_OUT)); (void)WOUT;

        if (layer == 0) {
#define LRU_VARS() bf16_t* GG = (bf16_t*)(ws + X_GG); float* REC = (float*)(ws + X_REC); bf16_t* XCB = (bf16_t*)(ws + X_XCB); float* XCF = (float*)(ws + X_XCF); \
            float* AB = (float*)(ws + X_AB); float* BB = (float*)(ws + X_BB); float* CAR = (float*)(ws + X_CARRY); bf16_t* YO = (bf16_t*)(ws + X_YIN); \
            (void)GG; (void)REC; (void)XCB; (void)XCF; (void)AB; (void)BB; (void)CAR; (void)YO;
            if (IN(Lb + 0)) { REPLOOP(Lb + 0) { PH_BEGIN(); ph_lru_in(lds, tid, ws, G, bid); } SEAM(Lb + 0); }
            if (IN(Lb + 1)) { REPLOOP(Lb + 1) { PH_BEGIN(); LRU_VARS();
                const float* cw = INP(I_LCW); const float* cb = INP(I_LCB);
                for (size_t i = gtid; i < (size_t)R * (D / 4); i += NGT) { const int row = (int)(i >> 9), c4 = (int)(i & 511) * 4;
                    const int t = row < RL ? (row & (SEQ - 1)) : ((row - RL) & (CTX - 1)), len = row < RL ? SEQ : CTX;
                    f32x4 a = *(const f32x4*)(cb + c4);
#pragma unroll
                    for (int k = 0; k < 4; ++k) { const int tt = t + k - 2; if (tt >= 0 && tt < len) a += *(const f32x4*)(cw + k * D + c4) * *(const f32x4*)(REC + (size_t)(row + k - 2) * D + c4); }
                    *(f32x4*)(XCF + (size_t)row * D + c4) = a; *(u32x2*)(XCB + (size_t)row * D + c4) = pk4(a); }
                } SEAM(Lb + 1);
            }
            if (IN(Lb + 2)) { REPLOOP(Lb + 2) { PH_BEGIN(); ph_lru_gate(lds, tid, ws, INP(I_LGB), G, bid); } SEAM(Lb + 2); }
            if (IN(Lb + 3)) { REPLOOP(Lb + 3) { PH_BEGIN(); LRU_VARS();
                LAS float* Al = (LAS float*)lds; LAS float* Bl = (LAS float*)(lds + 65536); LAS float* seg = (LAS float*)(lds + RING_BYTES + 1024);
                bf16_t* PC = (bf16_t*)(ws + X_PC); bf16_t* HL = (bf16_t*)(ws + X_HL);
                const int ch = tid & 63, sg = tid >> 6;
#pragma unroll 1
                for (int task = bid; task < 2 * 36 * 32; task += G) { const int cg = task & 31, pm = (task >> 5) % 36, dir = task / (36 * 32); const int ch0 = cg * 64;
                    const float* ag = AB + ((size_t)dir * R + pm * 256) * D + ch0; const float* bg = BB + ((size_t)dir * R + pm * 256) * D + ch0;
#pragma unroll
                    for (int i = 0; i < 8; ++i) { const int e = tid + 512 * i, r = e >> 4, c4 = (e & 15) * 4;
                        *(LAS f32x4*)(Al + r * 64 + c4) = *(const f32x4*)(ag + (size_t)r * D + c4); *(LAS f32x4*)(Bl + r * 64 + c4) = *(const f32x4*)(bg + (size_t)r * D + c4); }
                    __syncthreads();
                    float p = 1.f, h = 0.f;
#pragma unroll 8
                    for (int i = 0; i < 32; ++i) { const int r = dir == 0 ? 32 * sg + i : 255 - (32 * sg + i); const float a = Al[r * 64 + ch], b = Bl[r * 64 + ch]; p *= a; h = a * h + b; Al[r * 64 + ch] = p; Bl[r * 64 + ch] = h; }
                    seg[(sg * 64 + ch) * 2] = p; seg[(sg * 64 + ch) * 2 + 1] = h;
                    __syncthreads();
                    float cp = 1.f, chh = 0.f;
                    for (int k = 0; k < sg; ++k) { const float sp_ = seg[(k * 64 + ch) * 2], sh_ = seg[(k * 64 + ch) * 2 + 1]; chh = sp_ * chh + sh_; cp *= sp_; }
                    if (sg == 7) { float* cpz = CAR + ((size_t)(dir * 36 + pm) * 2) * D + ch0 + ch; cpz[0] = cp * p; cpz[D] = p * chh + h; }
                    const size_t ob = ((size_t)dir * R + pm * 256) * D + ch0 + ch;
#pragma unroll 8
                    for (int i = 0; i < 32; ++i) { const int r = dir == 0 ? 32 * sg + i : 255 - (32 * sg + i); const float pl = Al[r * 64 + ch], hl = Bl[r * 64 + ch];
                        PC[ob + (size_t)r * D] = f2bf(pl * cp); HL[ob + (size_t)r * D] = f2bf(hl + pl * chh); }
                    __syncthreads();
                }
                } SEAM(Lb + 3);
            }
            if (IN(Lb + 4)) { REPLOOP(Lb + 4) { PH_BEGIN(); LRU_VARS();
                float* CIN = (float*)(ws + X_CIN);
                for (size_t i = gtid; i < (size_t)NB * 2 * D; i += NGT) { const int ch = (int)(i & (D - 1)), dir = (int)(i >> 11) & 1, b = (int)(i >> 12);
                    float h = 0.f;
#pragma unroll 1
                    for (int s = 0; s < 9; ++s) { const int pm = s == 0 ? 32 + b : (dir == 0 ? b * 8 + (s - 1) : b * 8 + (8 - s));
                        CIN[((size_t)dir * 36 + pm) * D + ch] = h; const float* cp = CAR + ((size_t)(dir * 36 + pm) * 2) * D + ch; h = cp[0] * h + cp[D]; } }
                } SEAM(Lb + 4);
            }
            if (IN(Lb + 5)) { REPLOOP(Lb + 5) { PH_BEGIN(); LRU_VARS();
                const float* CIN = (const float*)(ws + X_CIN); const bf16_t* PC = (const bf16_t*)(ws + X_PC); const bf16_t* HL = (const bf16_t*)(ws + X_HL);
                for (size_t i = gtid; i < (size_t)R * (D / 4); i += NGT) { const int row = (int)(i >> 9), c4 = (int)(i & 511) * 4, pm = row >> 8; const size_t o = (size_t)row * D + c4;
                    const u32x2 pf = *(const u32x2*)(PC + o), hf = *(const u32x2*)(HL + o), pb = *(const u32x2*)(PC + (size_t)R * D + o), hb = *(const u32x2*)(HL + (size_t)R * D + o), gg = *(const u32x2*)(GG + o);
                    const f32x4 cf = *(const f32x4*)(CIN + (size_t)pm * D + c4), cb = *(const f32x4*)(CIN + ((size_t)36 + pm) * D + c4);
#define UNPK(w) (f32x4){__uint_as_float((w).x << 16), __uint_as_float((w).x & 0xffff0000u), __uint_as_float((w).y << 16), __uint_as_float((w).y & 0xffff0000u)}
                    const f32x4 y = UNPK(gg) * ((UNPK(hf) + UNPK(pf) * cf) + (UNPK(hb) + UNPK(pb) * cb));
#undef UNPK
                    *(u32x2*)(YO + o) = pk4(y); }
                } SEAM(Lb + 5);
            }
        } else if (layer == 1) {
            if (IN(Lb + 0)) { REPLOOP(Lb + 0) { PH_BEGIN(); ph_qkv(lds, tid, ws, 0, G, bid); } SEAM(Lb + 0); }
            if (IN(Lb + 1)) { REPLOOP(Lb + 1) { PH_BEGIN(); ph_attn_dif(lds, tid, ws, G, bid); } SEAM(Lb + 1); }
            if (IN(Lb + 2)) { REPLOOP(Lb + 2) { PH_BEGIN(); float* OD = (float*)(ws + X_OD); bf16_t* DO = (bf16_t*)(ws + X_DO);
                const float* dl = INP(I_DLAM); const float lam_init = 0.8f - 0.6f * 0.7408182206817179f;
                const float s1 = wave_sum(dl[lane] * dl[64 + lane]), s2 = wave_sum(dl[128 + lane] * dl[192 + lane]);
                const float lamf = expf(s1) - expf(s2) + lam_init;
                const f32x4 sub = *(const f32x4*)(INP(I_DSUB) + ((lane & 31) * 4)) * (1.f - lam_init);
                for (int row = gw; row < R; row += NGW) {
#pragma unroll
                    for (int j = 0; j < 8; ++j) { const size_t o = (size_t)row * D + j * 256 + lane * 4; const f32x4 v = *(const f32x4*)(OD + o) - *(const f32x4*)(OD + (size_t)R * D + o) * lamf;
                        float ss = (v[0] * v[0] + v[1] * v[1]) + (v[2] * v[2] + v[3] * v[3]);
#pragma unroll
                        for (int x = 1; x < 32; x <<= 1) ss += __shfl_xor(ss, x);
                        const float rs = 1.f / sqrtf(ss * (1.f / 128.f) + LN_EPS);
                        *(u32x2*)(DO + o) = pk4(v * rs * sub); }
                }
                } SEAM(Lb + 2);
            }
        } else if (layer == 2) {
            if (IN(Lb + 0)) { REPLOOP(Lb + 0) { PH_BEGIN(); ph_ret_qkvg(lds, tid, ws, G, bid); } SEAM(Lb + 0); }
            if (IN(Lb + 1)) { REPLOOP(Lb + 1) { PH_BEGIN(); ph_ret_s(lds, tid, ws, G, bid); } SEAM(Lb + 1); }
            if (IN(Lb + 2)) { REPLOOP(Lb + 2) { PH_BEGIN(); ph_ret_kv(lds, tid, ws, G, bid); } SEAM(Lb + 2); }
            if (IN(Lb + 3)) { REPLOOP(Lb + 3) { PH_BEGIN(); bf16_t* B3 = (bf16_t*)(ws + X_B3); float* KVT = (float*)(ws + X_KVT);
                for (size_t i = gtid; i < (size_t)64 * 32768; i += NGT) { const int e4 = (int)(i & 32767), hd = (int)(i >> 15) & 15, b = (int)(i >> 19);
                    const int h = hd >> 1, dir = hd & 1; const int dv = e4 >> 6, dk = (e4 & 63) * 4;
                    const float cdec = ex2(256.f * ret_log2g(dir ? 7 - h : h));
                    f32x4 acc = {0.f, 0.f, 0.f, 0.f};
#pragma unroll 1
                    for (int s = 0; s < 9; ++s) { const int pm = s == 0 ? 32 + b : (dir == 0 ? b * 8 + (s - 1) : b * 8 + (8 - s));
                        *(u32x2*)(B3 + (((size_t)pm * 8 + h) * 512 + dv) * 768 + dir * 256 + dk) = pk4(acc);
                        acc = acc * cdec + *(const f32x4*)(KVT + (((size_t)pm * 16 + hd) * 512 + dv) * 256 + dk); }
                }
                } SEAM(Lb + 3);
            }
            if (IN(Lb + 4)) { REPLOOP(Lb + 4) { PH_BEGIN(); ph_ret_out(lds, tid, ws, G, bid); } SEAM(Lb + 4); }
            if (IN(Lb + 5)) { REPLOOP(Lb + 5) { PH_BEGIN(); float* O2 = (float*)(ws + X_O2); bf16_t* RO = (bf16_t*)(ws + X_RO); bf16_t* SG = (bf16_t*)(ws + X_SG);
                for (int row = gw; row < R; row += NGW) {
#pragma unroll
                    for (int hh = 0; hh < 8; ++hh) { const size_t o = (size_t)row * 4096 + hh * 512 + lane * 4; const f32x4 v0 = *(const f32x4*)(O2 + o), v1 = *(const f32x4*)(O2 + o + 256);
                        const float ss = wave_sum((v0[0] * v0[0] + v0[1] * v0[1]) + (v0[2] * v0[2] + v0[3] * v0[3]) + (v1[0] * v1[0] + v1[1] * v1[1]) + (v1[2] * v1[2] + v1[3] * v1[3]));
                        const float rs = 1.f / sqrtf(ss * (1.f / 512.f) + LN_EPS);
                        const u32x2 g0 = *(const u32x2*)(SG + o), g1 = *(const u32x2*)(SG + o + 256);
                        f32x4 ga, gb2; ga[0] = __uint_as_float(g0.x << 16); ga[1] = __uint_as_float(g0.x & 0xffff0000u); ga[2] = __uint_as_float(g0.y << 16); ga[3] = __uint_as_float(g0.y & 0xffff0000u);
                        gb2[0] = __uint_as_float(g1.x << 16); gb2[1] = __uint_as_float(g1.x & 0xffff0000u); gb2[2] = __uint_as_float(g1.y << 16); gb2[3] = __uint_as_float(g1.y & 0xffff0000u);
                        *(u32x2*)(RO + o) = pk4(v0 * rs * ga); *(u32x2*)(RO + o + 256) = pk4(v1 * rs * gb2); }
                }
                } SEAM(Lb + 5);
            }
        } else {
            if (IN(Lb + 0)) { REPLOOP(Lb + 0) { PH_BEGIN(); ph_qkv(lds, tid, ws, 1, G, bid); } SEAM(Lb + 0); }
            if (IN(Lb + 1)) { REPLOOP(Lb + 1) { PH_BEGIN(); ph_attn_swa(lds, tid, ws, INP(I_SSINK), G, bid); } SEAM(Lb + 1); }
        }

        if (IN(Lb + 7)) { REPLOOP(Lb + 7) { PH_BEGIN(); LAYER_VARS(); if (layer == 2) ph_resid<4096>(lds, tid, ws, YIN, WOUT, nrows, modl + 2 * D, G, bid); else ph_resid<D>(lds, tid, ws, YIN, WOUT, nrows, modl + 2 * D, G, bid); } SEAM(Lb + 7); }
#pragma unroll 1
        for (int which = 0; which < 2; ++which) {
            if (which == 1) {
                if (IN(Lb + 9)) { REPLOOP(Lb + 9) { PH_BEGIN(); ph_up(lds, tid, ws, layer, nrows, G, bid); } SEAM(Lb + 9); }
                if (IN(Lb + 10)) { REPLOOP(Lb + 10) { PH_BEGIN(); LAYER_VARS(); ph_resid<FF>(lds, tid, ws, (const bf16_t*)(ws + X_ACT), (const bf16_t*)(ws + W_MLP2) + (size_t)layer * D * FF, nrows, modl + 5 * D, G, bid); } SEAM(Lb + 10); }
            }
            const int pid = Lb + (which == 0 ? 8 : 11);
            if (IN(pid)) { REPLOOP(pid) { PH_BEGIN(); LAYER_VARS();
                const float* lg = INP(I_LNG) + (size_t)(layer * 2 + which) * D; const float* lb = INP(I_LNB) + (size_t)(layer * 2 + which) * D;
                const bool fin = (layer == DEPTH - 1 && which == 1);
                const float* mbase = which == 0 ? modl + 3 * D : modl + 5 * MODW;
                for (int t = gw; t < 2048; t += NGW) {
                  int r0, nr, rc = -1;
                  if (nrows == RL) { r0 = 4 * t; nr = 4; } else if (t < 1024) { rc = RL + t; r0 = 3 * t; nr = 3; } else { r0 = 3072 + (t - 1024) * 5; nr = 5; }
#pragma unroll 1
                  for (int q = (rc >= 0 ? -1 : 0); q < nr; ++q) { const int row = q < 0 ? rc : r0 + q;
                    const float* tp = Ts + (size_t)row * D + lane * 4;
                    f32x4 v[8]; float s = 0.f;
if (row < RL) {
#pragma unroll
                        for (int j = 0; j < 8; ++j) v[j] = *(const f32x4*)(tp + 256 * j);
                    } else {
                        const float* hp0 = Hs + (size_t)row * D + lane * 4; const float* gp = modl + 4 * MODW + (which == 0 ? 2 : 5) * D + lane * 4;
                        const float* pk = (const float*)(ws + X_PARTK) + (size_t)(row - RL) * D + lane * 4;
#pragma unroll
                        for (int j = 0; j < 8; ++j) { f32x4 a = *(const f32x4*)(pk + 256 * j);
#pragma unroll
                            for (int ks = 1; ks < 8; ++ks) a += *(const f32x4*)(pk + (size_t)ks * RC * D + 256 * j);
                            v[j] = *(const f32x4*)(hp0 + 256 * j) * ALPHA + *(const f32x4*)(gp + 256 * j) * a; }
                    }
#pragma unroll
                    for (int j = 0; j < 8; ++j) s += (v[j][0] + v[j][1]) + (v[j][2] + v[j][3]);
                    const float mean = wave_sum(s) * (1.f / D); float s2 = 0.f;
#pragma unroll
                    for (int j = 0; j < 8; ++j) { v[j] = v[j] - mean; s2 += (v[j][0] * v[j][0] + v[j][1] * v[j][1]) + (v[j][2] * v[j][2] + v[j][3] * v[j][3]); }
                    const float rstd = 1.f / sqrtf(wave_sum(s2) * (1.f / D) + LN_EPS);
                    const float* mp = mbase + (size_t)mod_row(row) * MODW;
                    float* hp = (fin ? args.out : Hs) + (size_t)row * D + lane * 4;
#pragma unroll
                    for (int j = 0; j < 8; ++j) { const int c = lane * 4 + 256 * j; const f32x4 y = v[j] * rstd * *(const f32x4*)(lg + c) + *(const f32x4*)(lb + c);
                        *(f32x4*)(hp + 256 * j) = y;
                        if (!fin) { const f32x4 sh = *(const f32x4*)(mp + c), sc = *(const f32x4*)(mp + D + c); *(u32x2*)(Us + (size_t)row * D + c) = pk4(y * (sc + 1.f) + sh); } }
                  }
                }
                } SEAM(pid);
            }
        }
    }
#undef IN
#undef SEAM
}

__global__ void marker_kernel(float* out, int n, float v) { const int i = blockIdx.x * blockDim.x + threadIdx.x; if (i < n) out[i] = v; }

static bool phase_used(int ph) {
    if (ph < 3) return true;
    const int layer = (ph - 3) / 12, k = (ph - 3) % 12;
    if (k >= 7) return true;
    const int nmix[4] = {6, 3, 6, 2};
    return k < nmix[layer];
}

extern "C" void kernel_launch(void* const* d_in, const int* in_sizes, int n_in, void* d_out, int out_size, void* d_ws, size_t ws_size, hipStream_t stream) {
    static int grid = 0;
    if (grid == 0) {
        int dev = 0, cus = 0;
        if (hipGetDevice(&dev) != hipSuccess || hipDeviceGetAttribute(&cus, hipDeviceAttributeMultiprocessorCount, dev) != hipSuccess) { grid = -1; }
        else if (hipFuncSetAttribute((const void*)fwd, hipFuncAttributeMaxDynamicSharedMemorySize, LDS_BYTES) != hipSuccess) { fprintf(stderr, "kernel_launch: hipFuncSetAttribute failed\n"); grid = -1; }
        else { int per_cu = 0; (void)hipOccupancyMaxActiveBlocksPerMultiprocessor(&per_cu, (const void*)fwd, NTHR, LDS_BYTES); (void)hipGetLastError(); grid = cus; }
    }
    if (grid < 0 || n_in != 26 || out_size != RL * D || ws_size < WS_END) {
        fprintf(stderr, "kernel_launch: bad configuration (grid %d n_in %d out %d ws %zu need %zu)\n", grid, n_in, out_size, ws_size, (size_t)WS_END);
        hipLaunchKernelGGL(marker_kernel, dim3((out_size + 255) / 256), dim3(256), 0, stream, (float*)d_out, out_size, ws_size < WS_END ? 1000.f : 3000.f);
        return;
    }
    (void)hipMemsetAsync((char*)d_ws + WS_CTL, 0, CTL_BYTES, stream);
    Args a{};
    for (int i = 0; i < 26; ++i) a.in[i] = (const float*)d_in[i];
    a.out = (float*)d_out; a.ws = (unsigned char*)d_ws;
#if MK_MULTI
    for (int ph = 0; ph < NPHASE; ++ph) { if (!phase_used(ph)) continue; a.ph_lo = ph; a.ph_hi = ph + 1; hipLaunchKernelGGL(fwd, dim3(grid), dim3(NTHR), LDS_BYTES, stream, a); }
#else
    a.ph_lo = 0; a.ph_hi = NPHASE;
    hipLaunchKernelGGL(fwd, dim3(grid), dim3(NTHR), LDS_BYTES, stream, a);
#endif
}
```

Measured before the change: 5.763 ms.

## Fuse differential-attention epilogue, store LRU coefficients as bf16, deepen attention prefetch

Several changes land together. The LRU gate coefficients are now written as bf16, storing 1-a for precision, which halves the scan's traffic. The generic attention loop prefetches two tiles ahead, uses raw barriers and skips the rescale when the max is unchanged. A dedicated differential-attention unit computes both softmax maps per head and applies the lambda combine and sub-RMSNorm inline, which removes the fp32 OD intermediate and a separate phase. Pointer plumbing is moved into the input array. The bf16 recurrence coefficients risk accuracy loss in the long scan.

```diff
diff --git a/kernel.hip b/kernel.hip
--- a/kernel.hip
+++ b/kernel.hip
@@ -243,7 +243,7 @@
     }
 };
 struct EpiLruGate {
-    const float* XCF; const float* gb; const float* SP; float* AB; float* BB;
+    const float* XCF; const float* gb; const float* SP; bf16_t* AB; bf16_t* BB;
     __device__ __forceinline__ void operator()(const Acc& acc, const Unit& u, int wr, int wc, int fr, int fq) const {
         const int half = u.pn & 1, blk = (u.pn >> 1) & 7, dir = u.pn >> 4;
         EPI_ROWS(ai, m) { const int row = u.pm * 256 + ai * 128 + wr * 64 + m * 16 + fr;
@@ -254,8 +254,8 @@
 #pragma unroll
                 for (int j = 0; j < 4; ++j) { const float r = sigmoidf(rp[j]), ig = sigmoidf(ip[j]); const float la = sp[j] * r; const float a = ex2(la * LOG2E); const float y = 2.f * la;
                     const float om_p = -(y * (1.f + y * (0.5f + y * (1.f / 6.f + y * (1.f / 24.f + y * (1.f / 120.f)))))), om_e = 1.f - ex2(y * LOG2E); const float om = (y > -0.1f) ? om_p : om_e;
-                    av[j] = a; bv[j] = sqrtf(fmaxf(om, 0.f)) * ig * xc[j]; }
-                const size_t o = ((size_t)dir * R + row) * D + ch; *(f32x4*)(AB + o) = av; *(f32x4*)(BB + o) = bv; }
+                    const float oa_p = -(la * (1.f + la * (0.5f + la * (1.f / 6.f + la * (1.f / 24.f + la * (1.f / 120.f)))))); av[j] = (la > -0.1f) ? oa_p : 1.f - a; bv[j] = sqrtf(fmaxf(om, 0.f)) * ig * xc[j]; }
+                const size_t o = ((size_t)dir * R + row) * D + ch; *(u32x2*)(AB + o) = pk4(av); *(u32x2*)(BB + o) = pk4(bv); }
             asm volatile("" ::: "memory"); }
     }
 };
@@ -364,65 +364,49 @@
         for (int r = 0; r < 16; ++r) oacc[i][r] = 0.f;
     float m_run = -1e30f, l_run = 0.f;
     const int ntile = nt0 + nt1;
-    u32x4 kreg, vreg[NV];
-    { const bf16_t* kp = nt0 > 0 ? k0 : k1; const bf16_t* vp = nt0 > 0 ? vt0 : vt1;
-      kreg = *(const u32x4*)(kp + (size_t)srow * ldk + sch * 8);
-#pragma unroll
-      for (int i = 0; i < NV; ++i) vreg[i] = *(const u32x4*)(vp + (size_t)(srow + 64 * i) * ldvt + sch * 8); }
-#pragma unroll 1
-    for (int t = 0; t < ntile; ++t) {
-        LAS unsigned char* kb = lds + (t & 1) * BUF; LAS unsigned char* vb = kb + KT_BYTES;
-        *(LAS u32x4*)(kb + srow * 144 + sch * 16) = kreg;
-#pragma unroll
-        for (int i = 0; i < NV; ++i) { LAS unsigned char* p = vb + (srow + 64 * i) * 136 + sch * 16; *(LAS u32x2*)p = (u32x2){vreg[i].x, vreg[i].y}; *(LAS u32x2*)(p + 8) = (u32x2){vreg[i].z, vreg[i].w}; }
-        __syncthreads();
-        if (t + 1 < ntile) { const int t1 = t + 1; const bf16_t* kp = t1 < nt0 ? k0 + (size_t)(t1 * 64) * ldk : k1 + (size_t)((t1 - nt0) * 64) * ldk;
-            const bf16_t* vp = t1 < nt0 ? vt0 + t1 * 64 : vt1 + (t1 - nt0) * 64;
-            kreg = *(const u32x4*)(kp + (size_t)srow * ldk + sch * 8);
-#pragma unroll
-            for (int i = 0; i < NV; ++i) vreg[i] = *(const u32x4*)(vp + (size_t)(srow + 64 * i) * ldvt + sch * 8); }
-        f32x16 sacc[2];
-#pragma unroll
-        for (int a = 0; a < 2; ++a) {
-#pragma unroll
-            for (int r = 0; r < 16; ++r) sacc[a][r] = 0.f;
-#pragma unroll
-            for (int ks = 0; ks < 4; ++ks) { const bf16x8 kf = *(const LAS bf16x8*)(kb + (32 * a + c32) * 144 + ks * 32 + hi * 16); sacc[a] = __builtin_amdgcn_mfma_f32_32x32x16_bf16(kf, qf[ks], sacc[a], 0, 0, 0); }
-        }
-        if (band && t < nt0) { const int qp = qpos0 + 32 * w + c32;
-#pragma unroll
-            for (int a = 0; a < 2; ++a)
-#pragma unroll
-                for (int r = 0; r < 16; ++r) { const int kp = kpos0 + t * 64 + 32 * a + (r & 3) + 8 * (r >> 2) + 4 * hi; const int dlt = kp - qp; if (dlt > 128 || dlt < -128) sacc[a][r] = -INFINITY; } }
-        float mx = -INFINITY;
-#pragma unroll
-        for (int a = 0; a < 2; ++a)
-#pragma unroll
-            for (int r = 0; r < 16; ++r) mx = fmaxf(mx, sacc[a][r]);
-        mx = fmaxf(mx, __shfl_xor(mx, 32));
-        const float mnew = fmaxf(m_run, mx), alpha = ex2(m_run - mnew); m_run = mnew;
-        float ls = 0.f;
-#pragma unroll
-        for (int a = 0; a < 2; ++a)
-#pragma unroll
-            for (int r = 0; r < 16; ++r) { const float p = ex2(sacc[a][r] - mnew); sacc[a][r] = p; ls += p; }
-        l_run = l_run * alpha + ls;
-#pragma unroll
-        for (int i = 0; i < NDV; ++i)
-#pragma unroll
-            for (int r = 0; r < 16; ++r) oacc[i][r] *= alpha;
-        bf16x8 pf[4];
-#pragma unroll
-        for (int a = 0; a < 2; ++a)
-#pragma unroll
-            for (int jj = 0; jj < 2; ++jj) { u32x4 wv; wv.x = cvt_pk_bf16(sacc[a][8 * jj + 0], sacc[a][8 * jj + 1]); wv.y = cvt_pk_bf16(sacc[a][8 * jj + 2], sacc[a][8 * jj + 3]);
-                wv.z = cvt_pk_bf16(sacc[a][8 * jj + 4], sacc[a][8 * jj + 5]); wv.w = cvt_pk_bf16(sacc[a][8 * jj + 6], sacc[a][8 * jj + 7]); pf[2 * a + jj] = __builtin_bit_cast(bf16x8, wv); }
-#pragma unroll
-        for (int i = 0; i < NDV; ++i)
-#pragma unroll
-            for (int j = 0; j < 4; ++j) { const LAS unsigned char* p = vb + (32 * i + c32) * 136 + (16 * j + 4 * hi) * 2; const u32x2 lo = *(const LAS u32x2*)p, hh = *(const LAS u32x2*)(p + 16);
-                const u32x4 wv = (u32x4){lo.x, lo.y, hh.x, hh.y}; oacc[i] = __builtin_amdgcn_mfma_f32_32x32x16_bf16(__builtin_bit_cast(bf16x8, wv), pf[j], oacc[i], 0, 0, 0); }
-    }
+    u32x4 kreg[2], vreg[2][NV];
+#define ATT_LOAD(set, tt) do { const int t1_ = (tt); const bf16_t* kp_ = t1_ < nt0 ? k0 + (size_t)(t1_ * 64) * ldk : k1 + (size_t)((t1_ - nt0) * 64) * ldk; \
+        const bf16_t* vp_ = t1_ < nt0 ? vt0 + t1_ * 64 : vt1 + (t1_ - nt0) * 64; kreg[set] = *(const u32x4*)(kp_ + (size_t)srow * ldk + sch * 8); \
+        _Pragma("unroll") for (int i_ = 0; i_ < NV; ++i_) vreg[set][i_] = *(const u32x4*)(vp_ + (size_t)(srow + 64 * i_) * ldvt + sch * 8); } while (0)
+    ATT_LOAD(0, 0); ATT_LOAD(1, 1);
+#define ATT_STEP(set, tt) do { const int t = (tt); \
+        LAS unsigned char* kb = lds + (set) * BUF; LAS unsigned char* vb = kb + KT_BYTES; \
+        *(LAS u32x4*)(kb + srow * 144 + sch * 16) = kreg[set]; \
+        _Pragma("unroll") for (int i = 0; i < NV; ++i) { LAS unsigned char* p = vb + (srow + 64 * i) * 136 + sch * 16; *(LAS u32x2*)p = (u32x2){vreg[set][i].x, vreg[set][i].y}; *(LAS u32x2*)(p + 8) = (u32x2){vreg[set][i].z, vreg[set][i].w}; } \
+        asm volatile("s_waitcnt lgkmcnt(0)" ::: "memory"); __builtin_amdgcn_s_barrier(); asm volatile("" ::: "memory"); \
+        if (t + 2 < ntile) ATT_LOAD(set, t + 2); \
+        f32x16 sacc[2]; \
+        _Pragma("unroll") for (int a = 0; a < 2; ++a) { \
+            _Pragma("unroll") for (int r = 0; r < 16; ++r) sacc[a][r] = 0.f; \
+            _Pragma("unroll") for (int ks = 0; ks < 4; ++ks) { const bf16x8 kf = *(const LAS bf16x8*)(kb + (32 * a + c32) * 144 + ks * 32 + hi * 16); sacc[a] = __builtin_amdgcn_mfma_f32_32x32x16_bf16(kf, qf[ks], sacc[a], 0, 0, 0); } } \
+        if (band && t < nt0) { const int qp = qpos0 + 32 * w + c32; \
+            _Pragma("unroll") for (int a = 0; a < 2; ++a) \
+            _Pragma("unroll") for (int r = 0; r < 16; ++r) { const int kp = kpos0 + t * 64 + 32 * a + (r & 3) + 8 * (r >> 2) + 4 * hi; const int dlt = kp - qp; if (dlt > 128 || dlt < -128) sacc[a][r] = -INFINITY; } } \
+        float mx = -INFINITY; \
+        _Pragma("unroll") for (int a = 0; a < 2; ++a) \
+        _Pragma("unroll") for (int r = 0; r < 16; ++r) mx = fmaxf(mx, sacc[a][r]); \
+        mx = fmaxf(mx, __shfl_xor(mx, 32)); \
+        const float mnew = fmaxf(m_run, mx); \
+        if (__any(mnew > m_run)) { const float alpha = ex2(m_run - mnew); l_run *= alpha; \
+            _Pragma("unroll") for (int i = 0; i < NDV; ++i) \
+            _Pragma("unroll") for (int r = 0; r < 16; ++r) oacc[i][r] *= alpha; } \
+        m_run = mnew; \
+        float ls = 0.f; \
+        _Pragma("unroll") for (int a = 0; a < 2; ++a) \
+        _Pragma("unroll") for (int r = 0; r < 16; ++r) { const float p = ex2(sacc[a][r] - mnew); sacc[a][r] = p; ls += p; } \
+        l_run += ls; \
+        bf16x8 pf[4]; \
+        _Pragma("unroll") for (int a = 0; a < 2; ++a) \
+        _Pragma("unroll") for (int jj = 0; jj < 2; ++jj) { u32x4 wv; wv.x = cvt_pk_bf16(sacc[a][8 * jj + 0], sacc[a][8 * jj + 1]); wv.y = cvt_pk_bf16(sacc[a][8 * jj + 2], sacc[a][8 * jj + 3]); \
+                wv.z = cvt_pk_bf16(sacc[a][8 * jj + 4], sacc[a][8 * jj + 5]); wv.w = cvt_pk_bf16(sacc[a][8 * jj + 6], sacc[a][8 * jj + 7]); pf[2 * a + jj] = __builtin_bit_cast(bf16x8, wv); } \
+        _Pragma("unroll") for (int i = 0; i < NDV; ++i) \
+        _Pragma("unroll") for (int j = 0; j < 4; ++j) { const LAS unsigned char* p = vb + (32 * i + c32) * 136 + (16 * j + 4 * hi) * 2; const u32x2 lo = *(const LAS u32x2*)p, hh = *(const LAS u32x2*)(p + 16); \
+                const u32x4 wv = (u32x4){lo.x, lo.y, hh.x, hh.y}; oacc[i] = __builtin_amdgcn_mfma_f32_32x32x16_bf16(__builtin_bit_cast(bf16x8, wv), pf[j], oacc[i], 0, 0, 0); } \
+    } while (0)
+#pragma unroll 1
+    for (int tt = 0; tt < ntile; tt += 2) { ATT_STEP(0, tt); ATT_STEP(1, tt + 1); }
+#undef ATT_STEP
+#undef ATT_LOAD
     float lt = l_run + __shfl_xor(l_run, 32);
     if (has_sink) lt += ex2(sink_l2 - m_run);
     const float inv = 1.f / lt;
@@ -432,7 +416,101 @@
 #pragma unroll
         for (int g = 0; g < 4; ++g) { const int col = 32 * i + 8 * g + 4 * hi; const f32x4 v = (f32x4){oacc[i][4 * g], oacc[i][4 * g + 1], oacc[i][4 * g + 2], oacc[i][4 * g + 3]} * inv;
             if (OUTBF) *(u32x2*)((bf16_t*)o + (size_t)row * ldo + col) = pk4(v); else *(f32x4*)((float*)o + (size_t)row * ldo + col) = v; }
-    __syncthreads();
+    asm volatile("s_waitcnt lgkmcnt(0)" ::: "memory"); __builtin_amdgcn_s_barrier(); asm volatile("" ::: "memory");
+}
+
+constexpr int DA_KP = 272, DA_KT = 64 * DA_KP, DA_VT = 128 * 136, DA_BUF = DA_KT + DA_VT, DA_Q = 2 * DA_BUF, DA_QW = 32 * DA_KP;
+__device__ __forceinline__ void attn_dif_unit(LAS unsigned char* lds, const int tid, const bf16_t* q, const bf16_t* k0, const bf16_t* k1, const bf16_t* vt0, const bf16_t* vt1,
+                                              int nt0, int nt1, float lamf, const float* sub, float subscale, bf16_t* o) {
+    const int lane = tid & 63, w = tid >> 6, c32 = lane & 31, hi = lane >> 5, srow = tid >> 3, sch = tid & 7;
+    LAS unsigned char* qb = lds + DA_Q + w * DA_QW;
+#pragma unroll
+    for (int i = 0; i < 8; ++i) { int lq = lane; asm volatile("" : "+v"(lq)); const int e = lq + 64 * i, r = e >> 4, c = e & 15;
+        *(LAS u32x4*)(qb + r * DA_KP + c * 16) = *(const u32x4*)((const char*)q + (unsigned)(((32 * w + r) * D + c * 8) * 2)); }
+    f32x16 oacc[2][4];
+#pragma unroll
+    for (int m = 0; m < 2; ++m)
+#pragma unroll
+        for (int i = 0; i < 4; ++i)
+#pragma unroll
+            for (int r = 0; r < 16; ++r) oacc[m][i][r] = 0.f;
+    float m_run[2] = {-1e30f, -1e30f}, l_run[2] = {0.f, 0.f};
+    const int ntile = nt0 + nt1;
+    u32x4 kreg[2], vreg[2];
+    const unsigned koff = (unsigned)(srow * D + sch * 8) * 2u, voff = (unsigned)(srow * NTOK + sch * 8) * 2u;
+#define DA_LOAD(tt) do { const int t1_ = (tt); const char* kp_ = (const char*)(t1_ < nt0 ? k0 + (size_t)(t1_ * 64) * D : k1 + (size_t)((t1_ - nt0) * 64) * D); \
+        const char* vp_ = (const char*)(t1_ < nt0 ? vt0 + t1_ * 64 : vt1 + (t1_ - nt0) * 64); \
+        _Pragma("unroll") for (int i_ = 0; i_ < 2; ++i_) { kreg[i_] = *(const u32x4*)(kp_ + koff + i_ * 128); vreg[i_] = *(const u32x4*)(vp_ + voff + i_ * (64 * NTOK * 2)); } } while (0)
+    DA_LOAD(0);
+#pragma unroll 1
+    for (int t = 0; t < ntile; ++t) {
+        LAS unsigned char* kb = lds + (t & 1) * DA_BUF; LAS unsigned char* vb = kb + DA_KT;
+#pragma unroll
+        for (int i = 0; i < 2; ++i) { *(LAS u32x4*)(kb + srow * DA_KP + (sch + 8 * i) * 16) = kreg[i];
+            LAS unsigned char* p = vb + (srow + 64 * i) * 136 + sch * 16; *(LAS u32x2*)p = (u32x2){vreg[i].x, vreg[i].y}; *(LAS u32x2*)(p + 8) = (u32x2){vreg[i].z, vreg[i].w}; }
+        asm volatile("s_waitcnt lgkmcnt(0)" ::: "memory"); __builtin_amdgcn_s_barrier(); asm volatile("" ::: "memory");
+        if (t + 1 < ntile) DA_LOAD(t + 1);
+#pragma unroll
+        for (int m = 0; m < 2; ++m) {
+            f32x16 sacc[2];
+#pragma unroll
+            for (int a = 0; a < 2; ++a) {
+#pragma unroll
+                for (int r = 0; r < 16; ++r) sacc[a][r] = 0.f;
+#pragma unroll
+                for (int ks = 0; ks < 4; ++ks) { const bf16x8 kf = *(const LAS bf16x8*)(kb + (32 * a + c32) * DA_KP + m * 128 + ks * 32 + hi * 16);
+                    const bf16x8 qf = *(const LAS bf16x8*)(qb + c32 * DA_KP + m * 128 + ks * 32 + hi * 16); sacc[a] = __builtin_amdgcn_mfma_f32_32x32x16_bf16(kf, qf, sacc[a], 0, 0, 0); }
+            }
+            float mx = -INFINITY;
+#pragma unroll
+            for (int a = 0; a < 2; ++a)
+#pragma unroll
+                for (int r = 0; r < 16; ++r) mx = fmaxf(mx, sacc[a][r]);
+            mx = fmaxf(mx, __shfl_xor(mx, 32));
+            const float mnew = fmaxf(m_run[m], mx);
+            { const float alpha = ex2(m_run[m] - mnew); l_run[m] *= alpha;
+#pragma unroll
+                for (int i = 0; i < 4; ++i)
+#pragma unroll
+                    for (int r = 0; r < 16; ++r) oacc[m][i][r] *= alpha; }
+            m_run[m] = mnew;
+            float ls = 0.f;
+#pragma unroll
+            for (int a = 0; a < 2; ++a)
+#pragma unroll
+                for (int r = 0; r < 16; ++r) { const float p = ex2(sacc[a][r] - mnew); sacc[a][r] = p; ls += p; }
+            l_run[m] += ls;
+            bf16x8 pf[4];
+#pragma unroll
+            for (int a = 0; a < 2; ++a)
+#pragma unroll
+                for (int jj = 0; jj < 2; ++jj) { u32x4 wv; wv.x = cvt_pk_bf16(sacc[a][8 * jj + 0], sacc[a][8 * jj + 1]); wv.y = cvt_pk_bf16(sacc[a][8 * jj + 2], sacc[a][8 * jj + 3]);
+                    wv.z = cvt_pk_bf16(sacc[a][8 * jj + 4], sacc[a][8 * jj + 5]); wv.w = cvt_pk_bf16(sacc[a][8 * jj + 6], sacc[a][8 * jj + 7]); pf[2 * a + jj] = __builtin_bit_cast(bf16x8, wv); }
+#pragma unroll
+            for (int i = 0; i < 4; ++i)
+#pragma unroll
+                for (int j = 0; j < 4; ++j) { const LAS unsigned char* p = vb + (32 * i + c32) * 136 + (16 * j + 4 * hi) * 2; const u32x2 lo = *(const LAS u32x2*)p, hh = *(const LAS u32x2*)(p + 16);
+                    const u32x4 wv = (u32x4){lo.x, lo.y, hh.x, hh.y}; oacc[m][i] = __builtin_amdgcn_mfma_f32_32x32x16_bf16(__builtin_bit_cast(bf16x8, wv), pf[j], oacc[m][i], 0, 0, 0); }
+            __builtin_amdgcn_sched_barrier(0);
+        }
+    }
+#undef DA_LOAD
+    const float inv0 = 1.f / (l_run[0] + __shfl_xor(l_run[0], 32)), inv1 = lamf / (l_run[1] + __shfl_xor(l_run[1], 32));
+    float ss = 0.f;
+#pragma unroll
+    for (int i = 0; i < 4; ++i)
+#pragma unroll
+        for (int r = 0; r < 16; ++r) { const float v = oacc[0][i][r] * inv0 - oacc[1][i][r] * inv1; oacc[0][i][r] = v; ss += v * v; }
+    ss += __shfl_xor(ss, 32);
+    const float rs = subscale / sqrtf(ss * (1.f / 128.f) + LN_EPS);
+    int c32b = c32, hib = hi; asm volatile("" : "+v"(c32b), "+v"(hib));
+    const unsigned ob = (unsigned)((32 * w + c32b) * D + 4 * hib) * 2u; const float* subp = sub + 4 * hib;
+#pragma unroll
+    for (int i = 0; i < 4; ++i)
+#pragma unroll
+        for (int g = 0; g < 4; ++g) { const int col = 32 * i + 8 * g; const f32x4 sb = *(const f32x4*)(subp + col);
+            const f32x4 v = (f32x4){oacc[0][i][4 * g], oacc[0][i][4 * g + 1], oacc[0][i][4 * g + 2], oacc[0][i][4 * g + 3]} * rs * sb; *(u32x2*)((char*)o + ob + col * 2) = pk4(v); }
+    asm volatile("s_waitcnt lgkmcnt(0)" ::: "memory"); __builtin_amdgcn_s_barrier(); asm volatile("" ::: "memory");
 }
 
 #define XB_TMO      128
@@ -497,11 +575,11 @@
 }
 
 constexpr int NWAVES = 8, NTHR = 512;
-constexpr int RING_BYTES = 131072, MISC_OFF = RING_BYTES + 320, LDS_BYTES = 147456;
+constexpr int RING_BYTES = 131072, LDS_BYTES = 147456, MISC_OFF = LDS_BYTES - 128, SEG_OFF = LDS_BYTES - 8192;
 constexpr int CW_BAR = 4096;
 constexpr int NPHASE = 3 + 12 * DEPTH;
 
-struct Args { const float* in[26]; float* out; unsigned char* ws; int ph_lo, ph_hi; };
+struct Args { const float* in[28]; int ph_lo, ph_hi; };
 enum { I_X = 0, I_C, I_CTX, I_CCTX, I_ADAW, I_ADAB, I_LNG, I_LNB, I_W1, I_W2, I_LIN, I_LCW, I_LCB, I_LGW, I_LGB, I_LLAM, I_LOUT, I_DQKV, I_DLAM, I_DSUB, I_DOUT, I_RQKVG, I_ROUT, I_SQKV, I_SSINK, I_SOUT };
 
 __device__ __forceinline__ unsigned pk2(float lo, float hi) { return cvt_pk_bf16(lo, hi); }
@@ -522,8 +600,6 @@
     base += nitems;
 }
 
-__device__ __forceinline__ unsigned char* launder_ptr(unsigned char* p) { unsigned long long w = (unsigned long long)p; unsigned l = (unsigned)w, h = (unsigned)(w >> 32);
-    asm volatile("" : "+v"(l), "+v"(h)); l = __builtin_amdgcn_readfirstlane(l); h = __builtin_amdgcn_readfirstlane(h); return (unsigned char*)(((unsigned long long)h << 32) | l); }
 __device__ __forceinline__ const float* input_ptr(const Args& a, int k) { asm volatile("" : "+v"(k)); k = __builtin_amdgcn_readfirstlane(k); return a.in[k]; }
 #define PHFN __device__ __forceinline__
 PHFN void ph_lru_in(LAS unsigned char* lds, const int tid, unsigned char* ws, int G, int bid) {
@@ -533,7 +609,7 @@
 }
 PHFN void ph_lru_gate(LAS unsigned char* lds, const int tid, unsigned char* ws, const float* gb, int G, int bid) {
     pg8::Order<MapLruGate> S; S.init(R / 256, 32, G, bid, 256, MapLruGate{(const char*)(ws + X_XCB), (const char*)(ws + W_LRU_G)});
-    EpiLruGate E{(const float*)(ws + X_XCF), gb, (const float*)(ws + WS_SP), (float*)(ws + X_AB), (float*)(ws + X_BB)};
+    EpiLruGate E{(const float*)(ws + X_XCF), gb, (const float*)(ws + WS_SP), (bf16_t*)(ws + X_AB), (bf16_t*)(ws + X_BB)};
     pg8::gemm_phase<EpiLruGate, pg8::Order<MapLruGate>, true>(lds, tid, 256, D, 256, S, E);
 }
 PHFN void ph_qkv(LAS unsigned char* lds, const int tid, unsigned char* ws, int swa, int G, int bid) {
@@ -571,17 +647,19 @@
     EpiMlpUp E{(bf16_t*)(ws + X_ACT)};
     pg8::gemm_phase<EpiMlpUp, pg8::Order<MapPlain>, true>(lds, tid, D, D, D, S, E);
 }
-PHFN void ph_attn_dif(LAS unsigned char* lds, const int tid, unsigned char* ws, int G, int bid) {
-    const bf16_t* Q1 = (const bf16_t*)(ws + X_Q1); const bf16_t* K1 = (const bf16_t*)(ws + X_K1); const bf16_t* VT1 = (const bf16_t*)(ws + X_VT1); float* OD = (float*)(ws + X_OD);
-#pragma unroll 1
-    for (int u = bid; u < 1152; u += G) {
-        int b, h, mm, qrow, nt0;
-        if (u < 1024) { const int qb = u & 7; mm = (u >> 3) & 1; h = (u >> 4) & 15; b = u >> 8; qrow = b * SEQ + qb * 256; nt0 = 32; }
-        else { const int v = u - 1024; mm = v & 1; h = (v >> 1) & 15; b = v >> 5; qrow = RL + b * CTX; nt0 = 0; }
-        const int hc = h * 128 + mm * 64;
+PHFN void ph_attn_dif(LAS unsigned char* lds, const int tid, unsigned char* ws, const float* dl, const float* subln, int G, int bid) {
+    const bf16_t* Q1 = (const bf16_t*)(ws + X_Q1); const bf16_t* K1 = (const bf16_t*)(ws + X_K1); const bf16_t* VT1 = (const bf16_t*)(ws + X_VT1); bf16_t* DO = (bf16_t*)(ws + X_DO);
+    const int lane = tid & 63; const float lam_init = 0.8f - 0.6f * 0.7408182206817179f;
+    const float s1 = wave_sum(dl[lane] * dl[64 + lane]), s2 = wave_sum(dl[128 + lane] * dl[192 + lane]);
+    const float lamf = expf(s1) - expf(s2) + lam_init;
+#pragma unroll 1
+    for (int u = bid; u < 576; u += G) {
+        int b, h, qrow, nt0;
+        if (u < 512) { const int qb = u & 7; h = (u >> 3) & 15; b = u >> 7; qrow = b * SEQ + qb * 256; nt0 = 32; }
+        else { const int v = u - 512; h = v & 15; b = v >> 4; qrow = RL + b * CTX; nt0 = 0; }
+        const int hc = h * 128;
         const bf16_t* vt = VT1 + ((size_t)(b * 16 + h) * 128) * NTOK;
-        attn_unit<128, false>(lds, tid, Q1 + (size_t)qrow * D + hc, D, K1 + (size_t)(b * SEQ) * D + hc, K1 + (size_t)(RL + b * CTX) * D + hc, D,
-                              vt, vt + SEQ, NTOK, nt0, 4, false, 0, 0, false, 0.f, OD + (size_t)mm * R * D + (size_t)qrow * D + h * 128, D);
+        attn_dif_unit(lds, tid, Q1 + (size_t)qrow * D + hc, K1 + (size_t)(b * SEQ) * D + hc, K1 + (size_t)(RL + b * CTX) * D + hc, vt, vt + SEQ, nt0, 4, lamf, subln, 1.f - lam_init, DO + (size_t)qrow * D + hc);
     }
 }
 PHFN void ph_attn_swa(LAS unsigned char* lds, const int tid, unsigned char* ws, const float* sink, int G, int bid) {
@@ -602,7 +680,7 @@
     const int layer = (ph - 3) / 12, k = (ph - 3) % 12;
     if (k == 7) return 14; if (k == 8 || k == 11) return 15; if (k == 9) return 16; if (k == 10) return 17;
     if (layer == 0) return k == 0 ? 2 : (k == 2 ? 4 : 3);
-    if (layer == 1) return 5 + k;
+    if (layer == 1) return k == 0 ? 5 : 6;
     if (layer == 2) return k == 0 ? 8 : (k <= 2 ? 9 : (k == 4 ? 11 : 10));
     return 12 + k;
 }
@@ -618,14 +696,14 @@
     LAS unsigned char* lds = (LAS unsigned char*)lds_raw;
     for (int u = threadIdx.x; u < (LDS_BYTES - RING_BYTES) / 4; u += NTHR) ((LAS unsigned*)(lds + RING_BYTES))[u] = 0u;
     __syncthreads();
-    (void)xcd_barrier_post((unsigned*)(args.ws + WS_CTL) + CW_BAR, (volatile LAS unsigned*)(lds + MISC_OFF) + 8);
+    (void)xcd_barrier_post((unsigned*)((unsigned char*)input_ptr(args, 27) + WS_CTL) + CW_BAR, (volatile LAS unsigned*)(lds + MISC_OFF) + 8);
 #ifdef PH_TEST
     const int lo = PH_TEST, hi = PH_TEST + 1;
 #else
     const int lo = args.ph_lo, hi = args.ph_hi;
 #endif
 #define IN(k) (lo <= (k) && (k) < hi)
-#define PH_BEGIN() int tid = threadIdx.x, bid = blockIdx.x, G = gridDim.x; unsigned char* ws = launder_ptr(args.ws); \
+#define PH_BEGIN() int tid = threadIdx.x, bid = blockIdx.x, G = gridDim.x; unsigned char* ws = (unsigned char*)input_ptr(args, 27); \
     asm volatile("" : "+v"(tid), "+v"(bid), "+v"(G)); bid = __builtin_amdgcn_readfirstlane(bid); G = __builtin_amdgcn_readfirstlane(G); \
     const int lane = tid & 63, wave = __builtin_amdgcn_readfirstlane(tid >> 6); \
     const int gw = bid * NWAVES + wave, NGW = G * NWAVES; const size_t gtid = (size_t)bid * NTHR + tid, NGT = (size_t)G * NTHR; \
@@ -634,7 +712,7 @@
     float* Hs = (float*)(ws + WS_H); float* Ts = (float*)(ws + WS_T); bf16_t* Us = (bf16_t*)(ws + WS_U); \
     (void)MOD; (void)SP; (void)PART; (void)Hs; (void)Ts; (void)Us;
 #define INP(k) input_ptr(args, (k))
-#define SEAM(k) do { if ((k) + 1 < hi) { unsigned char* wsb = launder_ptr(args.ws); XcdBarrier bar; bar.bar = (unsigned*)(wsb + WS_CTL) + CW_BAR; bar.x = xb_xcc_id(); \
+#define SEAM(k) do { if ((k) + 1 < hi) { unsigned char* wsb = (unsigned char*)input_ptr(args, 27); XcdBarrier bar; bar.bar = (unsigned*)(wsb + WS_CTL) + CW_BAR; bar.x = xb_xcc_id(); \
     bar.st = (volatile LAS unsigned*)(lds + MISC_OFF) + 8; for (int nb_ = 0; nb_ < NBAR; ++nb_) xcd_barrier(bar); } } while (0)
 
     if (IN(0)) { REPLOOP(0) { PH_BEGIN();
@@ -707,7 +785,7 @@
 
         if (layer == 0) {
 #define LRU_VARS() bf16_t* GG = (bf16_t*)(ws + X_GG); float* REC = (float*)(ws + X_REC); bf16_t* XCB = (bf16_t*)(ws + X_XCB); float* XCF = (float*)(ws + X_XCF); \
-            float* AB = (float*)(ws + X_AB); float* BB = (float*)(ws + X_BB); float* CAR = (float*)(ws + X_CARRY); bf16_t* YO = (bf16_t*)(ws + X_YIN); \
+            bf16_t* AB = (bf16_t*)(ws + X_AB); bf16_t* BB = (bf16_t*)(ws + X_BB); float* CAR = (float*)(ws + X_CARRY); bf16_t* YO = (bf16_t*)(ws + X_YIN); \
             (void)GG; (void)REC; (void)XCB; (void)XCF; (void)AB; (void)BB; (void)CAR; (void)YO;
             if (IN(Lb + 0)) { REPLOOP(Lb + 0) { PH_BEGIN(); ph_lru_in(lds, tid, ws, G, bid); } SEAM(Lb + 0); }
             if (IN(Lb + 1)) { REPLOOP(Lb + 1) { PH_BEGIN(); LRU_VARS();
@@ -722,15 +800,16 @@
             }
             if (IN(Lb + 2)) { REPLOOP(Lb + 2) { PH_BEGIN(); ph_lru_gate(lds, tid, ws, INP(I_LGB), G, bid); } SEAM(Lb + 2); }
             if (IN(Lb + 3)) { REPLOOP(Lb + 3) { PH_BEGIN(); LRU_VARS();
-                LAS float* Al = (LAS float*)lds; LAS float* Bl = (LAS float*)(lds + 65536); LAS float* seg = (LAS float*)(lds + RING_BYTES + 1024);
+                LAS float* Al = (LAS float*)lds; LAS float* Bl = (LAS float*)(lds + 65536); LAS float* seg = (LAS float*)(lds + SEG_OFF);
                 bf16_t* PC = (bf16_t*)(ws + X_PC); bf16_t* HL = (bf16_t*)(ws + X_HL);
                 const int ch = tid & 63, sg = tid >> 6;
 #pragma unroll 1
                 for (int task = bid; task < 2 * 36 * 32; task += G) { const int cg = task & 31, pm = (task >> 5) % 36, dir = task / (36 * 32); const int ch0 = cg * 64;
-                    const float* ag = AB + ((size_t)dir * R + pm * 256) * D + ch0; const float* bg = BB + ((size_t)dir * R + pm * 256) * D + ch0;
-#pragma unroll
-                    for (int i = 0; i < 8; ++i) { const int e = tid + 512 * i, r = e >> 4, c4 = (e & 15) * 4;
-                        *(LAS f32x4*)(Al + r * 64 + c4) = *(const f32x4*)(ag + (size_t)r * D + c4); *(LAS f32x4*)(Bl + r * 64 + c4) = *(const f32x4*)(bg + (size_t)r * D + c4); }
+                    const bf16_t* ag = AB + ((size_t)dir * R + pm * 256) * D + ch0; const bf16_t* bg = BB + ((size_t)dir * R + pm * 256) * D + ch0;
+#pragma unroll
+                    for (int i = 0; i < 8; ++i) { const int e = tid + 512 * i, r = e >> 4, c4 = (e & 15) * 4; const u32x2 wa = *(const u32x2*)(ag + (size_t)r * D + c4), wb = *(const u32x2*)(bg + (size_t)r * D + c4);
+                        *(LAS f32x4*)(Al + r * 64 + c4) = (f32x4){1.f - __uint_as_float(wa.x << 16), 1.f - __uint_as_float(wa.x & 0xffff0000u), 1.f - __uint_as_float(wa.y << 16), 1.f - __uint_as_float(wa.y & 0xffff0000u)};
+                        *(LAS f32x4*)(Bl + r * 64 + c4) = (f32x4){__uint_as_float(wb.x << 16), __uint_as_float(wb.x & 0xffff0000u), __uint_as_float(wb.y << 16), __uint_as_float(wb.y & 0xffff0000u)}; }
                     __syncthreads();
                     float p = 1.f, h = 0.f;
 #pragma unroll 8
@@ -770,23 +849,7 @@
             }
         } else if (layer == 1) {
             if (IN(Lb + 0)) { REPLOOP(Lb + 0) { PH_BEGIN(); ph_qkv(lds, tid, ws, 0, G, bid); } SEAM(Lb + 0); }
-            if (IN(Lb + 1)) { REPLOOP(Lb + 1) { PH_BEGIN(); ph_attn_dif(lds, tid, ws, G, bid); } SEAM(Lb + 1); }
-            if (IN(Lb + 2)) { REPLOOP(Lb + 2) { PH_BEGIN(); float* OD = (float*)(ws + X_OD); bf16_t* DO = (bf16_t*)(ws + X_DO);
-                const float* dl = INP(I_DLAM); const float lam_init = 0.8f - 0.6f * 0.7408182206817179f;
-                const float s1 = wave_sum(dl[lane] * dl[64 + lane]), s2 = wave_sum(dl[128 + lane] * dl[192 + lane]);
-                const float lamf = expf(s1) - expf(s2) + lam_init;
-                const f32x4 sub = *(const f32x4*)(INP(I_DSUB) + ((lane & 31) * 4)) * (1.f - lam_init);
-                for (int row = gw; row < R; row += NGW) {
-#pragma unroll
-                    for (int j = 0; j < 8; ++j) { const size_t o = (size_t)row * D + j * 256 + lane * 4; const f32x4 v = *(const f32x4*)(OD + o) - *(const f32x4*)(OD + (size_t)R * D + o) * lamf;
-                        float ss = (v[0] * v[0] + v[1] * v[1]) + (v[2] * v[2] + v[3] * v[3]);
-#pragma unroll
-                        for (int x = 1; x < 32; x <<= 1) ss += __shfl_xor(ss, x);
-                        const float rs = 1.f / sqrtf(ss * (1.f / 128.f) + LN_EPS);
-                        *(u32x2*)(DO + o) = pk4(v * rs * sub); }
-                }
-                } SEAM(Lb + 2);
-            }
+            if (IN(Lb + 1)) { REPLOOP(Lb + 1) { PH_BEGIN(); ph_attn_dif(lds, tid, ws, INP(I_DLAM), INP(I_DSUB), G, bid); } SEAM(Lb + 1); }
         } else if (layer == 2) {
             if (IN(Lb + 0)) { REPLOOP(Lb + 0) { PH_BEGIN(); ph_ret_qkvg(lds, tid, ws, G, bid); } SEAM(Lb + 0); }
             if (IN(Lb + 1)) { REPLOOP(Lb + 1) { PH_BEGIN(); ph_ret_s(lds, tid, ws, G, bid); } SEAM(Lb + 1); }
@@ -860,7 +923,7 @@
                     for (int j = 0; j < 8; ++j) { v[j] = v[j] - mean; s2 += (v[j][0] * v[j][0] + v[j][1] * v[j][1]) + (v[j][2] * v[j][2] + v[j][3] * v[j][3]); }
                     const float rstd = 1.f / sqrtf(wave_sum(s2) * (1.f / D) + LN_EPS);
                     const float* mp = mbase + (size_t)mod_row(row) * MODW;
-                    float* hp = (fin ? args.out : Hs) + (size_t)row * D + lane * 4;
+                    float* hp = (fin ? (float*)input_ptr(args, 26) : Hs) + (size_t)row * D + lane * 4;
 #pragma unroll
                     for (int j = 0; j < 8; ++j) { const int c = lane * 4 + 256 * j; const f32x4 y = v[j] * rstd * *(const f32x4*)(lg + c) + *(const f32x4*)(lb + c);
                         *(f32x4*)(hp + 256 * j) = y;
@@ -881,7 +944,7 @@
     if (ph < 3) return true;
     const int layer = (ph - 3) / 12, k = (ph - 3) % 12;
     if (k >= 7) return true;
-    const int nmix[4] = {6, 3, 6, 2};
+    const int nmix[4] = {6, 2, 6, 2};
     return k < nmix[layer];
 }
 
@@ -901,7 +964,7 @@
     (void)hipMemsetAsync((char*)d_ws + WS_CTL, 0, CTL_BYTES, stream);
     Args a{};
     for (int i = 0; i < 26; ++i) a.in[i] = (const float*)d_in[i];
-    a.out = (float*)d_out; a.ws = (unsigned char*)d_ws;
+    a.in[26] = (const float*)d_out; a.in[27] = (const float*)d_ws;
 #if MK_MULTI
     for (int ph = 0; ph < NPHASE; ++ph) { if (!phase_used(ph)) continue; a.ph_lo = ph; a.ph_hi = ph + 1; hipLaunchKernelGGL(fwd, dim3(grid), dim3(NTHR), LDS_BYTES, stream, a); }
 #else
```

Result: faster. 5.628 ms (-2.3%).
